# Kernel optimization log

Measured on AMD Instinct MI355X. Metric: run time of the kernel, lower is better.

## Reference

```python
import jax, jax.numpy as jnp
from jax import lax
import numpy as np


D_MODEL = 2048
BATCH = 2
SEQ = 8192
DEPTH = 4

A_WIDTH = D_MODEL // 2
A_HEADS = 8
A_HEAD_DIM = A_WIDTH // A_HEADS
CONV_WIDTH = 4
LRU_C = 8.0
B_HEADS = 4
B_KEY_WIDTH = D_MODEL // 4
B_VAL_WIDTH = D_MODEL // 2
B_DK = B_KEY_WIDTH // B_HEADS
B_DV = B_VAL_WIDTH // B_HEADS
B_RANK = 16
GATE_NORMALIZER = 16.0
C_HEADS = 8
C_EXPAND = 128
C_KEY_WIDTH = C_HEADS * C_EXPAND
C_VAL_WIDTH = D_MODEL // 2
C_DV = C_VAL_WIDTH // C_HEADS
N_BRANCH = 3
CHUNK = 64
D_FF = 5632
EPS = 1e-6
EXP_CLIP = 80.0

IN_SPLITS = (A_WIDTH, A_WIDTH,
             B_KEY_WIDTH, B_KEY_WIDTH, B_VAL_WIDTH, B_VAL_WIDTH,
             B_RANK,
             C_KEY_WIDTH, C_KEY_WIDTH, C_VAL_WIDTH, C_VAL_WIDTH,
             N_BRANCH * D_MODEL)
IN_WIDTH = sum(IN_SPLITS)


def rms_norm(x, g):
    xf = x.astype(jnp.float32)
    y = xf * lax.rsqrt(jnp.mean(xf * xf, axis=-1, keepdims=True) + EPS)
    return (y * g.astype(jnp.float32)).astype(x.dtype)


def head_rms_norm(o, g):
    return o * lax.rsqrt(jnp.mean(o * o, axis=-1, keepdims=True) + EPS) * g.astype(jnp.float32)


def swiglu(h, w_gate, w_up, w_down):
    return (jax.nn.silu(h @ w_gate) * (h @ w_up)) @ w_down


def causal_depthwise_conv(x, w, b):
    s = x.shape[1]
    xp = jnp.pad(x, ((0, 0), (CONV_WIDTH - 1, 0), (0, 0)))
    out = b
    for k in range(CONV_WIDTH):
        out = out + xp[:, k:k + s] * w[k]
    return out


def rg_lru(x, w_a, b_a, w_x, b_x, lam):
    bsz, s, w = x.shape
    f32 = jnp.float32
    xf = x.astype(f32)
    xh = xf.reshape(bsz, s, A_HEADS, A_HEAD_DIM)
    r = jax.nn.sigmoid(jnp.einsum('bshi,hij->bshj', xh, w_a.astype(f32)).reshape(bsz, s, w) + b_a.astype(f32))
    i = jax.nn.sigmoid(jnp.einsum('bshi,hij->bshj', xh, w_x.astype(f32)).reshape(bsz, s, w) + b_x.astype(f32))
    log_a = -LRU_C * r * jax.nn.softplus(-lam.astype(f32))
    a = jnp.exp(log_a)
    u = jnp.sqrt(-jnp.expm1(2.0 * log_a)) * (i * xf)

    def combine(left, right):
        a1, b1 = left
        a2, b2 = right
        return a1 * a2, a2 * b1 + b2

    _, h = lax.associative_scan(combine, (a, u), axis=1)
    return h.astype(x.dtype)


def chunked_gated_linear_attention(q, k, v, log_f):
    bsz, s, h, dk = q.shape
    dv = v.shape[-1]
    n = s // CHUNK

    def to_chunks(t):
        return t.reshape(bsz, n, CHUNK, h, t.shape[-1]).transpose(1, 0, 3, 2, 4)

    causal = jnp.tril(jnp.ones((CHUNK, CHUNK), dtype=bool))[:, :, None]

    def step(state, inp):
        qc, kc, vc, gc = inp
        b = jnp.cumsum(gc, axis=2)
        diff = b[:, :, :, None, :] - b[:, :, None, :, :]
        decay = jnp.where(causal, jnp.exp(jnp.where(causal, diff, 0.0)), 0.0)
        scores = jnp.einsum('bhid,bhjd,bhijd->bhij', qc, kc, decay)
        o = (jnp.einsum('bhij,bhjv->bhiv', scores, vc)
             + jnp.einsum('bhid,bhdv->bhiv', qc * jnp.exp(b), state))
        b_last = b[:, :, -1:, :]
        state = (state * jnp.exp(b_last[:, :, 0, :, None])
                 + jnp.einsum('bhjd,bhjv->bhdv', kc * jnp.exp(b_last - b), vc))
        return state, o

    s0 = jnp.zeros((bsz, h, dk, dv), jnp.float32)
    _, o = lax.scan(step, s0, (to_chunks(q), to_chunks(k), to_chunks(v), to_chunks(log_f)))
    return o.transpose(1, 0, 3, 2, 4).reshape(bsz, s, h, dv)


def token_mixing(h, lb, w_in, conv_w, conv_b, lru_w_a, lru_b_a, lru_w_x, lru_b_x, lru_lambda,
                 gla_w2, gla_b2, gla_norm_g, hgrn_norm_g, w_br_a, w_br_b, w_br_c, w_out):
    bsz, s, _ = h.shape
    f32 = jnp.float32
    offsets = np.cumsum(IN_SPLITS)[:-1].tolist()
    (a_x, a_gate, b_q, b_k, b_v, b_g, b_lr,
     c_q, c_f, c_i, c_g, merge) = jnp.split(h @ w_in, offsets, axis=-1)

    a_conv = causal_depthwise_conv(a_x, conv_w, conv_b)
    y_a = jax.nn.gelu(a_gate) * rg_lru(a_conv, lru_w_a, lru_b_a, lru_w_x, lru_b_x, lru_lambda)

    q_b = b_q.astype(f32).reshape(bsz, s, B_HEADS, B_DK) * (B_DK ** -0.5)
    k_b = b_k.astype(f32).reshape(bsz, s, B_HEADS, B_DK)
    v_b = b_v.astype(f32).reshape(bsz, s, B_HEADS, B_DV)
    log_alpha = jax.nn.log_sigmoid((b_lr @ gla_w2 + gla_b2).astype(f32)) / GATE_NORMALIZER
    o_b = chunked_gated_linear_attention(q_b, k_b, v_b, log_alpha.reshape(bsz, s, B_HEADS, B_DK))
    y_b = (head_rms_norm(o_b, gla_norm_g).reshape(bsz, s, B_VAL_WIDTH)
           * jax.nn.silu(b_g.astype(f32))).astype(h.dtype)

    q_c = jax.nn.silu(c_q.astype(f32)).reshape(bsz, s, C_HEADS, C_EXPAND)
    f_logit = c_f.astype(f32)
    log_f = jax.nn.log_sigmoid(f_logit) + jnp.log1p(lb * jnp.exp(jnp.minimum(-f_logit, EXP_CLIP)))
    k_c = (1.0 - lb) * jax.nn.sigmoid(-f_logit)
    o_c = chunked_gated_linear_attention(
        q_c, k_c.reshape(bsz, s, C_HEADS, C_EXPAND),
        c_i.astype(f32).reshape(bsz, s, C_HEADS, C_DV), log_f.reshape(bsz, s, C_HEADS, C_EXPAND))
    y_c = (head_rms_norm(o_c, hgrn_norm_g).reshape(bsz, s, C_VAL_WIDTH)
           * jax.nn.sigmoid(c_g.astype(f32))).astype(h.dtype)

    g_a, g_b, g_c = jnp.split(jax.nn.sigmoid(merge), N_BRANCH, axis=-1)
    merged = g_a * (y_a @ w_br_a) + g_b * (y_b @ w_br_b) + g_c * (y_c @ w_br_c)
    return merged @ w_out


def setup_inputs(seed: int = 0) -> dict:
    key = jax.random.key(seed)
    ks = jax.random.split(key, 32)
    f32 = jnp.float32

    def w(k, shape, fan_in):
        return jax.random.normal(k, shape, f32) * (fan_in ** -0.5)

    def gain(k, shape):
        return 1.0 + 0.02 * jax.random.normal(k, shape, f32)

    def bias(k, shape):
        return 0.02 * jax.random.normal(k, shape, f32)

    L = DEPTH
    u = jax.random.uniform(ks[14], (L, A_WIDTH), f32, 0.9, 0.999)
    a0 = u ** (1.0 / LRU_C)
    lru_lambda = jnp.log(a0) - jnp.log1p(-a0)
    return {
        'x': jax.random.normal(ks[0], (BATCH, SEQ, D_MODEL), f32),
        'ffn1_pre_g': gain(ks[1], (L, D_MODEL)),
        'ffn1_w_gate': w(ks[2], (L, D_MODEL, D_FF), D_MODEL),
        'ffn1_w_up': w(ks[3], (L, D_MODEL, D_FF), D_MODEL),
        'ffn1_w_down': w(ks[4], (L, D_FF, D_MODEL), D_FF),
        'ffn1_post_g': gain(ks[5], (L, D_MODEL)),
        'mix_pre_g': gain(ks[6], (L, D_MODEL)),
        'w_in': w(ks[7], (L, D_MODEL, IN_WIDTH), D_MODEL),
        'conv_w': w(ks[8], (L, CONV_WIDTH, A_WIDTH), CONV_WIDTH),
        'conv_b': bias(ks[9], (L, A_WIDTH)),
        'lru_w_a': w(ks[10], (L, A_HEADS, A_HEAD_DIM, A_HEAD_DIM), A_HEAD_DIM),
        'lru_b_a': bias(ks[11], (L, A_WIDTH)),
        'lru_w_x': w(ks[12], (L, A_HEADS, A_HEAD_DIM, A_HEAD_DIM), A_HEAD_DIM),
        'lru_b_x': bias(ks[13], (L, A_WIDTH)),
        'lru_lambda': lru_lambda,
        'gla_w2': w(ks[15], (L, B_RANK, B_KEY_WIDTH), B_RANK),
        'gla_b2': bias(ks[16], (L, B_KEY_WIDTH)),
        'gla_norm_g': gain(ks[17], (L, B_DV)),
        'hgrn_lb_logits': jax.random.normal(ks[18], (L, C_KEY_WIDTH), f32),
        'hgrn_norm_g': gain(ks[19], (L, C_DV)),
        'w_br_a': w(ks[20], (L, A_WIDTH, D_MODEL), A_WIDTH),
        'w_br_b': w(ks[21], (L, B_VAL_WIDTH, D_MODEL), B_VAL_WIDTH),
        'w_br_c': w(ks[22], (L, C_VAL_WIDTH, D_MODEL), C_VAL_WIDTH),
        'w_out': w(ks[23], (L, D_MODEL, D_MODEL), D_MODEL),
        'mix_post_g': gain(ks[24], (L, D_MODEL)),
        'ffn2_pre_g': gain(ks[25], (L, D_MODEL)),
        'ffn2_w_gate': w(ks[26], (L, D_MODEL, D_FF), D_MODEL),
        'ffn2_w_up': w(ks[27], (L, D_MODEL, D_FF), D_MODEL),
        'ffn2_w_down': w(ks[28], (L, D_FF, D_MODEL), D_FF),
        'ffn2_post_g': gain(ks[29], (L, D_MODEL)),
    }


def reference(x, ffn1_pre_g, ffn1_w_gate, ffn1_w_up, ffn1_w_down, ffn1_post_g,
              mix_pre_g, w_in, conv_w, conv_b, lru_w_a, lru_b_a, lru_w_x, lru_b_x, lru_lambda,
              gla_w2, gla_b2, gla_norm_g, hgrn_lb_logits, hgrn_norm_g,
              w_br_a, w_br_b, w_br_c, w_out, mix_post_g,
              ffn2_pre_g, ffn2_w_gate, ffn2_w_up, ffn2_w_down, ffn2_post_g):
    lb_p = jax.nn.softmax(hgrn_lb_logits.astype(jnp.float32), axis=0)
    lb_all = jnp.cumsum(lb_p, axis=0) - lb_p[0:1]
    for l in range(DEPTH):
        x = x + 0.5 * rms_norm(swiglu(rms_norm(x, ffn1_pre_g[l]), ffn1_w_gate[l], ffn1_w_up[l],
                                      ffn1_w_down[l]), ffn1_post_g[l])
        mixed = token_mixing(rms_norm(x, mix_pre_g[l]), lb_all[l], w_in[l], conv_w[l], conv_b[l],
                             lru_w_a[l], lru_b_a[l], lru_w_x[l], lru_b_x[l], lru_lambda[l],
                             gla_w2[l], gla_b2[l], gla_norm_g[l], hgrn_norm_g[l],
                             w_br_a[l], w_br_b[l], w_br_c[l], w_out[l])
        x = x + rms_norm(mixed, mix_post_g[l])
        x = x + 0.5 * rms_norm(swiglu(rms_norm(x, ffn2_pre_g[l]), ffn2_w_gate[l], ffn2_w_up[l],
                                      ffn2_w_down[l]), ffn2_post_g[l])
    return x
```

## Files before the change

kernel.hip:

```cpp
#include <hip/hip_runtime.h>
#include <cstdio>
#include <cstdint>
#ifndef FP8_S0
#define FP8_S0 5
#endif
#ifndef FP8_F2_S0
#define FP8_F2_S0 5
#endif
#ifndef G8_L0
#define G8_L0 1
#endif
#ifndef LRUA_G
#define LRUA_G 5
#endif
#ifndef LRUC_G
#define LRUC_G 6
#endif
#ifndef REP_M2
#define REP_M2 1
#endif
#ifndef REP_M4
#define REP_M4 1
#endif
#ifndef REP_M5
#define REP_M5 1
#endif
#ifndef REP_M6
#define REP_M6 1
#endif
#ifndef REP_F1
#define REP_F1 1
#endif
#ifndef REP_F2
#define REP_F2 1
#endif
#ifndef REP_M1
#define REP_M1 1
#endif
#ifndef REP_M3
#define REP_M3 1
#endif
#ifndef REP_M7
#define REP_M7 1
#endif
#ifndef REP_M8
#define REP_M8 1
#endif
#ifndef REP_P0
#define REP_P0 1
#endif
#ifndef REP_LAG
#define REP_LAG 1
#endif
#ifndef REP_LAH
#define REP_LAH 1
#endif
#ifndef GEMM_SP2
#define GEMM_SP2 true
#endif
#ifndef GEMM_ALIGN
#define GEMM_ALIGN true
#endif
#ifndef PROBE_SECOND
#define PROBE_SECOND 0
#endif
#ifndef REP_RP
#define REP_RP 1
#endif
namespace pg8 {
#define PG8_LAS __attribute__((address_space(3)))
typedef unsigned short bf16_t;
typedef short bf16x8 __attribute__((ext_vector_type(8)));
typedef float f32x4 __attribute__((ext_vector_type(4)));
typedef unsigned u32x4 __attribute__((ext_vector_type(4)));
constexpr int BM = 256, BK = 64, HALF = 128, HTB = HALF * BK * 2  , STAGE_BYTES = 8 * HTB, NXCD = 8, WGM = 8;

__host__ __device__ __forceinline__ int lds_byte(int r, int c) { const int st = (r >> 4) * 2 + (c >> 5), rr = r & 15, cc = c & 31, ob = rr * 64 + cc * 2; return st * 1024 + (ob ^ (((ob >> 9) & 1) << 5)); }
__host__ __device__ __forceinline__ void stage_rc(int b, int& R, int& C) { const int st = b / 1024, sb = b % 1024, swz = sb ^ (((sb >> 9) & 1) << 5); R = (st >> 1) * 16 + swz / 64; C = (st & 1) * 32 + (swz % 64) / 2; }
__host__ __device__ __forceinline__ int perm32(int rho) { const int n = rho >> 4, i = rho & 15; return 8 * (i >> 2) + 4 * n + (i & 3); }

struct Unit { int pm, pn, seg; };
struct Gemm { const bf16_t* A; const bf16_t* Bt; int M, N, K, lda; };

struct StaticOrder {
    int nM, nN, nwg, G, c;
    __host__ __device__ void init(int M, int N, int G_, int c_) { nM = M / BM; nN = N / BM; nwg = nM * nN; G = G_; c = c_; }
    __host__ __device__ __forceinline__ bool next(int i, Unit& u) const {
        const long L = (long)i * G + c; if (L >= nwg) return false;
        int wgid = (int)L; { const int q = nwg / NXCD, r = nwg % NXCD, xcd = wgid % NXCD, off = wgid / NXCD; wgid = (xcd < r ? xcd * (q + 1) : r * (q + 1) + (xcd - r) * q) + off; }
        const int nig = WGM * nN, gid = wgid / nig, fm = gid * WGM, gsz = (nM - fm) < WGM ? (nM - fm) : WGM;
        u.pm = fm + ((wgid % nig) % gsz); u.pn = (wgid % nig) / gsz; u.seg = 0; return true;
    }
    __device__ __forceinline__ const char* pa(const Gemm& g, const Unit& u, size_t tstep) const { return (const char*)g.A + (size_t)u.pm * tstep; }
    __device__ __forceinline__ const char* pb(const Gemm& g, const Unit& u, size_t tstep) const { return (const char*)g.Bt + (size_t)u.pn * tstep; }
    __device__ __forceinline__ void a_ready(const Unit&) const {}
    __device__ __forceinline__ void done(const Unit&) const {}
};

typedef float f32x2c __attribute__((ext_vector_type(2))); typedef __bf16 bf16x2c __attribute__((ext_vector_type(2)));
__device__ __forceinline__ unsigned cvt_pk_bf16(float lo, float hi) { f32x2c v = {lo, hi}; bf16x2c b = __builtin_convertvector(v, bf16x2c); return __builtin_bit_cast(unsigned, b); }
typedef float f32x2 __attribute__((ext_vector_type(2)));
__device__ __forceinline__ float bf_lo(unsigned w) { return __uint_as_float(w << 16); }
__device__ __forceinline__ float bf_hi(unsigned w) { return __uint_as_float(w & 0xffff0000u); }
__device__ __forceinline__ float sigmoidf_fast(float x) { return __builtin_amdgcn_rcpf(1.0f + __builtin_amdgcn_exp2f(-1.44269504089f * x)); }
typedef unsigned u32x2 __attribute__((ext_vector_type(2)));

struct EpiF32 {
    static constexpr bool PERM = false, AFTER_DRAIN = false, SEGMENTED = false;
    float* C; int ldc;
    __device__ __forceinline__ void operator()(const f32x4 (&acc)[2][2][4][2], const Unit& u, int wr, int wc, int fr, int fq) const {
        const int row0 = u.pm * BM + wr * 64 + fr, col0 = u.pn * BM + wc * 32 + 4 * fq;
#pragma unroll
        for (int ai = 0; ai < 2; ++ai)
#pragma unroll
            for (int m = 0; m < 4; ++m) { float* rowp = C + (size_t)(row0 + ai * HALF + m * 16) * ldc + col0;
#pragma unroll
                for (int bj = 0; bj < 2; ++bj)
#pragma unroll
                    for (int n = 0; n < 2; ++n) *(f32x4*)(rowp + bj * HALF + n * 16) = acc[ai][bj][m][n]; }
    }
};
struct EpiRawBf16 {
    static constexpr bool PERM = true, AFTER_DRAIN = false, SEGMENTED = false;
    bf16_t* O; int ldc;
    __device__ __forceinline__ void operator()(const f32x4 (&acc)[2][2][4][2], const Unit& u, int wr, int wc, int fr, int fq) const {
        const int row0 = u.pm * BM + wr * 64 + fr, col0 = u.pn * BM + wc * 32 + 8 * fq;
#pragma unroll
        for (int ai = 0; ai < 2; ++ai)
#pragma unroll
            for (int m = 0; m < 4; ++m) { bf16_t* rowp = O + (size_t)(row0 + ai * HALF + m * 16) * ldc + col0;
#pragma unroll
                for (int bj = 0; bj < 2; ++bj) { const f32x4 v0 = acc[ai][bj][m][0], v1 = acc[ai][bj][m][1];
                    u32x4 w; w.x = cvt_pk_bf16(v0[0], v0[1]); w.y = cvt_pk_bf16(v0[2], v0[3]); w.z = cvt_pk_bf16(v1[0], v1[1]); w.w = cvt_pk_bf16(v1[2], v1[3]);
                    *(u32x4*)(rowp + bj * HALF) = w; } }
    }
};
struct EpiWin {
    static constexpr bool PERM = true, AFTER_DRAIN = false, SEGMENTED = false;
    bf16_t* O; int ldc; const float* lb;
    __device__ __forceinline__ void operator()(const f32x4 (&acc)[2][2][4][2], const Unit& u, int wr, int wc, int fr, int fq) const {
        const int row0 = u.pm * BM + wr * 64 + fr, colt = wc * 32 + 8 * fq;
        const int kind = (u.pn == 8 || u.pn == 9) ? 1 : ((u.pn >= 20 && u.pn < 24) ? 2 : ((u.pn >= 24 && u.pn < 28) ? 3 : 0));
        float lbv[2][8];
#pragma unroll
        for (int bj = 0; bj < 2; ++bj)
#pragma unroll
            for (int k = 0; k < 8; ++k) lbv[bj][k] = kind == 3 ? lb[(u.pn - 24) * BM + bj * HALF + colt + k] : 0.f;
#pragma unroll
        for (int ai = 0; ai < 2; ++ai)
#pragma unroll
            for (int m = 0; m < 4; ++m) { const size_t row = (size_t)(row0 + ai * HALF + m * 16);
#pragma unroll
                for (int bj = 0; bj < 2; ++bj) { const f32x4 v0 = acc[ai][bj][m][0], v1 = acc[ai][bj][m][1];
                    f32x4 x0 = v0, x1 = v1;
                    if (kind == 1) { x0 = x0 * 0.08838834764831845f; x1 = x1 * 0.08838834764831845f; }
                    else if (kind == 2) {
#pragma unroll
                        for (int j = 0; j < 4; ++j) { x0[j] = x0[j] * sigmoidf_fast(x0[j]); x1[j] = x1[j] * sigmoidf_fast(x1[j]); } }
                    else if (kind == 3) {
#pragma unroll
                        for (int j = 0; j < 4; ++j) { const float la = lbv[bj][j], lc = lbv[bj][4 + j];
                            x0[j] = 0.69314718056f * __builtin_amdgcn_logf(la + (1.0f - la) * sigmoidf_fast(x0[j])); x1[j] = 0.69314718056f * __builtin_amdgcn_logf(lc + (1.0f - lc) * sigmoidf_fast(x1[j])); } }
                    u32x4 w; w.x = cvt_pk_bf16(x0[0], x0[1]); w.y = cvt_pk_bf16(x0[2], x0[3]); w.z = cvt_pk_bf16(x1[0], x1[1]); w.w = cvt_pk_bf16(x1[2], x1[3]);
                    *(u32x4*)(O + row * ldc + u.pn * BM + colt + bj * HALF) = w; } }
    }
};
struct EpiWinGate {
    static constexpr bool PERM = true, AFTER_DRAIN = false, SEGMENTED = false;
    unsigned char* Q; float sc;
    __device__ __forceinline__ void operator()(const f32x4 (&acc)[2][2][4][2], const Unit& u, int wr, int wc, int fr, int fq) const {
        const int row0 = u.pm * BM + wr * 64 + fr, colt = wc * 32 + 8 * fq;
#pragma unroll
        for (int ai = 0; ai < 2; ++ai)
#pragma unroll
            for (int m = 0; m < 4; ++m) { const size_t row = (size_t)(row0 + ai * HALF + m * 16);
#pragma unroll
                for (int bj = 0; bj < 2; ++bj) { const f32x4 v0 = acc[ai][bj][m][0] * sc, v1 = acc[ai][bj][m][1] * sc; unsigned q[8];
#pragma unroll
                    for (int j = 0; j < 4; ++j) { const float s0 = 255.0f * __builtin_amdgcn_rcpf(1.0f + __builtin_amdgcn_exp2f(-1.44269504089f * __builtin_amdgcn_fmed3f(v0[j], -30.f, 30.f))) + 0.5f,
                                                              s1 = 255.0f * __builtin_amdgcn_rcpf(1.0f + __builtin_amdgcn_exp2f(-1.44269504089f * __builtin_amdgcn_fmed3f(v1[j], -30.f, 30.f))) + 0.5f;
                        q[j] = (unsigned)__builtin_amdgcn_fmed3f(s0, 1.0f, 255.0f); q[4 + j] = (unsigned)__builtin_amdgcn_fmed3f(s1, 1.0f, 255.0f); }
                    u32x2 w; w.x = q[0] | (q[1] << 8) | (q[2] << 16) | (q[3] << 24); w.y = q[4] | (q[5] << 8) | (q[6] << 16) | (q[7] << 24);
                    *(u32x2*)(Q + row * 6144 + u.pn * BM + colt + bj * HALF) = w; } }
    }
};
struct EpiWinFull {
    static constexpr bool PERM = true, AFTER_DRAIN = false, SEGMENTED = false;
    bf16_t* O; int ldc; unsigned char* Q; const float* lb;
    __device__ __forceinline__ void operator()(const f32x4 (&acc)[2][2][4][2], const Unit& u, int wr, int wc, int fr, int fq) const {
        const int row0 = u.pm * BM + wr * 64 + fr, colt = wc * 32 + 8 * fq; const bool gate = u.pn >= 36;
        const int kind = (u.pn == 8 || u.pn == 9) ? 1 : ((u.pn >= 20 && u.pn < 24) ? 2 : ((u.pn >= 24 && u.pn < 28) ? 3 : 0));
        float lbv[2][8];
#pragma unroll
        for (int bj = 0; bj < 2; ++bj)
#pragma unroll
            for (int k = 0; k < 8; ++k) lbv[bj][k] = kind == 3 ? lb[(u.pn - 24) * BM + bj * HALF + colt + k] : 0.f;
#pragma unroll
        for (int ai = 0; ai < 2; ++ai)
#pragma unroll
            for (int m = 0; m < 4; ++m) { const size_t row = (size_t)(row0 + ai * HALF + m * 16);
#pragma unroll
                for (int bj = 0; bj < 2; ++bj) { const f32x4 v0 = acc[ai][bj][m][0], v1 = acc[ai][bj][m][1];
                    if (gate) { unsigned q[8];
#pragma unroll
                        for (int j = 0; j < 4; ++j) { const float s0 = 255.0f * __builtin_amdgcn_rcpf(1.0f + __builtin_amdgcn_exp2f(-1.44269504089f * __builtin_amdgcn_fmed3f(v0[j], -30.f, 30.f))) + 0.5f,
                                                                  s1 = 255.0f * __builtin_amdgcn_rcpf(1.0f + __builtin_amdgcn_exp2f(-1.44269504089f * __builtin_amdgcn_fmed3f(v1[j], -30.f, 30.f))) + 0.5f;
                            q[j] = (unsigned)__builtin_amdgcn_fmed3f(s0, 1.0f, 255.0f); q[4 + j] = (unsigned)__builtin_amdgcn_fmed3f(s1, 1.0f, 255.0f); }
                        u32x2 w; w.x = q[0] | (q[1] << 8) | (q[2] << 16) | (q[3] << 24); w.y = q[4] | (q[5] << 8) | (q[6] << 16) | (q[7] << 24);
                        *(u32x2*)(Q + row * 6144 + (u.pn - 36) * BM + colt + bj * HALF) = w; }
                    else { f32x4 x0 = v0, x1 = v1;
                        if (kind == 1) { x0 = x0 * 0.08838834764831845f; x1 = x1 * 0.08838834764831845f; }
                        else if (kind == 2) {
#pragma unroll
                            for (int j = 0; j < 4; ++j) { x0[j] = x0[j] * sigmoidf_fast(x0[j]); x1[j] = x1[j] * sigmoidf_fast(x1[j]); } }
                        else if (kind == 3) {
#pragma unroll
                            for (int j = 0; j < 4; ++j) { const float la = lbv[bj][j], lc = lbv[bj][4 + j];
                                x0[j] = 0.69314718056f * __builtin_amdgcn_logf(la + (1.0f - la) * sigmoidf_fast(x0[j])); x1[j] = 0.69314718056f * __builtin_amdgcn_logf(lc + (1.0f - lc) * sigmoidf_fast(x1[j])); } }
                        u32x4 w; w.x = cvt_pk_bf16(x0[0], x0[1]); w.y = cvt_pk_bf16(x0[2], x0[3]); w.z = cvt_pk_bf16(x1[0], x1[1]); w.w = cvt_pk_bf16(x1[2], x1[3]);
                        *(u32x4*)(O + row * ldc + u.pn * BM + colt + bj * HALF) = w; } } }
    }
};
struct EpiGate8 {
    static constexpr bool PERM = true, AFTER_DRAIN = false, SEGMENTED = false;
    unsigned char* Q; const float* ba; const float* bx;
    __device__ __forceinline__ void operator()(const f32x4 (&acc)[2][2][4][2], const Unit& u, int wr, int wc, int fr, int fq) const {
        const int row0 = u.pm * BM + wr * 64 + fr, colt = wc * 32 + 8 * fq, ch = u.pn * HALF + colt;
        float b[2][8];
#pragma unroll
        for (int k = 0; k < 8; ++k) { b[0][k] = ba[ch + k]; b[1][k] = bx[ch + k]; }
#pragma unroll
        for (int ai = 0; ai < 2; ++ai)
#pragma unroll
            for (int m = 0; m < 4; ++m) { unsigned char* rowp = Q + (size_t)(row0 + ai * HALF + m * 16) * 2048 + u.pn * BM + colt;
#pragma unroll
                for (int bj = 0; bj < 2; ++bj) { const f32x4 v0 = acc[ai][bj][m][0], v1 = acc[ai][bj][m][1]; unsigned q[8];
#pragma unroll
                    for (int j = 0; j < 4; ++j) { q[j] = (unsigned)(255.0f * sigmoidf_fast(v0[j] + b[bj][j]) + 0.5f); q[4 + j] = (unsigned)(255.0f * sigmoidf_fast(v1[j] + b[bj][4 + j]) + 0.5f); }
                    u32x2 w; w.x = q[0] | (q[1] << 8) | (q[2] << 16) | (q[3] << 24); w.y = q[4] | (q[5] << 8) | (q[6] << 16) | (q[7] << 24);
                    *(u32x2*)(rowp + bj * HALF) = w; } }
    }
};
struct EpiSwiGLU {
    static constexpr bool PERM = true, AFTER_DRAIN = false, SEGMENTED = false;
    bf16_t* O; int ldc; PG8_LAS unsigned* mx;
    __device__ __forceinline__ void operator()(const f32x4 (&acc)[2][2][4][2], const Unit& u, int wr, int wc, int fr, int fq) const {
        const int row0 = u.pm * BM + wr * 64 + fr, col0 = u.pn * HALF + wc * 32 + 8 * fq;
        float lm = 0.f;
#pragma unroll
        for (int ai = 0; ai < 2; ++ai)
#pragma unroll
            for (int m = 0; m < 4; ++m) { bf16_t* rowp = O + (size_t)(row0 + ai * HALF + m * 16) * ldc + col0;
                float r[8];
#pragma unroll
                for (int n = 0; n < 2; ++n)
#pragma unroll
                    for (int j = 0; j < 4; ++j) { const float g = acc[ai][0][m][n][j], up = acc[ai][1][m][n][j]; r[n * 4 + j] = g * sigmoidf_fast(g) * up; }
                if (mx) {
#pragma unroll
                    for (int k = 0; k < 8; ++k) lm = fmaxf(lm, fabsf(r[k])); }
                u32x4 w; w.x = cvt_pk_bf16(r[0], r[1]); w.y = cvt_pk_bf16(r[2], r[3]); w.z = cvt_pk_bf16(r[4], r[5]); w.w = cvt_pk_bf16(r[6], r[7]);
                *(u32x4*)rowp = w; }
        if (mx) {
#pragma unroll
            for (int o = 1; o < 64; o <<= 1) lm = fmaxf(lm, __shfl_xor(lm, o));
            if ((fr | fq) == 0) __hip_atomic_fetch_max(mx, __float_as_uint(lm), __ATOMIC_RELAXED, __HIP_MEMORY_SCOPE_WORKGROUP);
            asm volatile("s_waitcnt lgkmcnt(0)" ::: "memory"); }
    }
};
__device__ __forceinline__ unsigned cvt_pk4_fp8(float a, float b, float c, float d) { int w = 0; w = __builtin_amdgcn_cvt_pk_fp8_f32(a, b, w, false); w = __builtin_amdgcn_cvt_pk_fp8_f32(c, d, w, true); return (unsigned)w; }
struct EpiSwiGLU8 {
    static constexpr bool PERM = true, AFTER_DRAIN = false, SEGMENTED = false;
    bf16_t* O; int ldc; float sc; unsigned char* O8; float s8; PG8_LAS unsigned* mx;
    __device__ __forceinline__ void operator()(const f32x4 (&acc)[2][2][4][2], const Unit& u, int wr, int wc, int fr, int fq) const {
        const int row0 = u.pm * BM + wr * 64 + fr, col0 = u.pn * HALF + wc * 32 + 8 * fq;
        float lm = 0.f;
#pragma unroll
        for (int ai = 0; ai < 2; ++ai)
#pragma unroll
            for (int m = 0; m < 4; ++m) { const size_t ro = (size_t)(row0 + ai * HALF + m * 16) * ldc + col0;
                float r[8];
#pragma unroll
                for (int n = 0; n < 2; ++n)
#pragma unroll
                    for (int j = 0; j < 4; ++j) { const float g = acc[ai][0][m][n][j] * sc, up = acc[ai][1][m][n][j] * sc; r[n * 4 + j] = g * sigmoidf_fast(g) * up; }
#pragma unroll
                for (int k = 0; k < 8; ++k) lm = fmaxf(lm, fabsf(r[k]));
                if (O8) {
#pragma unroll
                    for (int k = 0; k < 8; ++k) r[k] = __builtin_amdgcn_fmed3f(r[k] * s8, -448.0f, 448.0f);
                    u32x2 w; w.x = cvt_pk4_fp8(r[0], r[1], r[2], r[3]); w.y = cvt_pk4_fp8(r[4], r[5], r[6], r[7]); *(u32x2*)(O8 + ro) = w; }
                else {
                    u32x4 w; w.x = cvt_pk_bf16(r[0], r[1]); w.y = cvt_pk_bf16(r[2], r[3]); w.z = cvt_pk_bf16(r[4], r[5]); w.w = cvt_pk_bf16(r[6], r[7]);
                    *(u32x4*)(O + ro) = w; } }
        if (mx) {
#pragma unroll
            for (int o = 1; o < 64; o <<= 1) lm = fmaxf(lm, __shfl_xor(lm, o));
            if ((fr | fq) == 0) __hip_atomic_fetch_max(mx, __float_as_uint(lm), __ATOMIC_RELAXED, __HIP_MEMORY_SCOPE_WORKGROUP);
            asm volatile("s_waitcnt lgkmcnt(0)" ::: "memory"); }
    }
};
struct EpiRaw8 {
    static constexpr bool PERM = true, AFTER_DRAIN = false, SEGMENTED = false;
    bf16_t* O; int ldc; float sc;
    __device__ __forceinline__ void operator()(const f32x4 (&acc)[2][2][4][2], const Unit& u, int wr, int wc, int fr, int fq) const {
        const int row0 = u.pm * BM + wr * 64 + fr, col0 = u.pn * BM + wc * 32 + 8 * fq;
#pragma unroll
        for (int ai = 0; ai < 2; ++ai)
#pragma unroll
            for (int m = 0; m < 4; ++m) { bf16_t* rowp = O + (size_t)(row0 + ai * HALF + m * 16) * ldc + col0;
#pragma unroll
                for (int bj = 0; bj < 2; ++bj) { const f32x4 v0 = acc[ai][bj][m][0] * sc, v1 = acc[ai][bj][m][1] * sc;
                    u32x4 w; w.x = cvt_pk_bf16(v0[0], v0[1]); w.y = cvt_pk_bf16(v0[2], v0[3]); w.z = cvt_pk_bf16(v1[0], v1[1]); w.w = cvt_pk_bf16(v1[2], v1[3]);
                    *(u32x4*)(rowp + bj * HALF) = w; } }
    }
};
struct GateOrder : StaticOrder {
    __device__ __forceinline__ const char* pa(const Gemm& g, const Unit& u, size_t tstep) const { return (const char*)g.A + (size_t)(u.pn >> 1) * 512 + (size_t)u.pm * tstep; }
};
struct BranchOrder : StaticOrder {
    size_t astride, bstride;
    __device__ __forceinline__ bool next(int i, Unit& u) const { const int ti = i / 3, sg = i - 3 * ti; if (!StaticOrder::next(ti, u)) return false; u.seg = sg; return true; }
    __device__ __forceinline__ const char* pa(const Gemm& g, const Unit& u, size_t tstep) const { return (const char*)g.A + (size_t)u.seg * astride + (size_t)u.pm * tstep; }
    __device__ __forceinline__ const char* pb(const Gemm& g, const Unit& u, size_t tstep) const { return (const char*)g.Bt + (size_t)u.seg * bstride + (size_t)u.pn * tstep; }
};
__device__ __forceinline__ float ub0(unsigned w) { return (float)(w & 0xFFu); }
__device__ __forceinline__ float ub1(unsigned w) { return (float)((w >> 8) & 0xFFu); }
__device__ __forceinline__ float ub2(unsigned w) { return (float)((w >> 16) & 0xFFu); }
__device__ __forceinline__ float ub3(unsigned w) { return (float)(w >> 24); }
struct EpiBranchFused {
    static constexpr bool PERM = true, AFTER_DRAIN = false, SEGMENTED = true;
    const unsigned char* Q; bf16_t* MO; int ld;
    __device__ __forceinline__ void operator()(f32x4 (&acc)[2][2][4][2], const Unit& u, int wr, int wc, int fr, int fq) const {
        const int row0 = u.pm * BM + wr * 64 + fr, col0 = u.pn * BM + wc * 32 + 8 * fq; const int sg = u.seg; const bool fin = sg == 2;
        const unsigned char* qn = Q + (size_t)row0 * 6144 + sg * 2048 + col0; const unsigned char* qd = fin ? qn : qn + 2048;
        u32x2 gn[2][4][2], gd[2][4][2];
#define BR_LOAD(ai_) do { _Pragma("unroll") for (int m = 0; m < 4; ++m) _Pragma("unroll") for (int bj = 0; bj < 2; ++bj) { const size_t go = (size_t)((ai_) * HALF + m * 16) * 6144 + bj * HALF; \
            gn[ai_][m][bj] = *(const u32x2*)(qn + go); gd[ai_][m][bj] = *(const u32x2*)(qd + go); } } while (0)
        BR_LOAD(0); BR_LOAD(1);
#pragma unroll
        for (int ai = 0; ai < 2; ++ai) {
#pragma unroll
            for (int m = 0; m < 4; ++m)
#pragma unroll
                for (int bj = 0; bj < 2; ++bj) { const u32x2 a = gn[ai][m][bj], d = gd[ai][m][bj];
                    const float an[8] = {ub0(a.x), ub1(a.x), ub2(a.x), ub3(a.x), ub0(a.y), ub1(a.y), ub2(a.y), ub3(a.y)};
                    const float dn[8] = {ub0(d.x), ub1(d.x), ub2(d.x), ub3(d.x), ub0(d.y), ub1(d.y), ub2(d.y), ub3(d.y)};
                    float f[8];
#pragma unroll
                    for (int k = 0; k < 8; ++k) { const float rd = __builtin_amdgcn_rcpf(dn[k]); f[k] = an[k] * (fin ? (1.0f / 255.0f) : rd); }
                    f32x4 v0 = acc[ai][bj][m][0], v1 = acc[ai][bj][m][1];
                    v0[0] *= f[0]; v0[1] *= f[1]; v0[2] *= f[2]; v0[3] *= f[3]; v1[0] *= f[4]; v1[1] *= f[5]; v1[2] *= f[6]; v1[3] *= f[7];
                    acc[ai][bj][m][0] = v0; acc[ai][bj][m][1] = v1;
                    if (fin) { u32x4 w; w.x = cvt_pk_bf16(v0[0], v0[1]); w.y = cvt_pk_bf16(v0[2], v0[3]); w.z = cvt_pk_bf16(v1[0], v1[1]); w.w = cvt_pk_bf16(v1[2], v1[3]);
                        *(u32x4*)(MO + (size_t)(row0 + ai * HALF + m * 16) * ld + col0 + bj * HALF) = w; } }
        }
#undef BR_LOAD
    }
};

typedef int i32x4 __attribute__((ext_vector_type(4))); typedef int i32x8 __attribute__((ext_vector_type(8)));
__device__ __forceinline__ i32x8 cat8(const bf16x8 a, const bf16x8 b) { const i32x4 x = __builtin_bit_cast(i32x4, a), y = __builtin_bit_cast(i32x4, b); return __builtin_shufflevector(x, y, 0, 1, 2, 3, 4, 5, 6, 7); }
__device__ __forceinline__ void mfma_fp8_acc(f32x4& acc, const i32x8 b, const i32x8 a) { asm volatile("v_mfma_f32_16x16x128_f8f6f4 %0, %1, %2, %0" : "+v"(acc) : "v"(b), "v"(a)); }
template <class Epi, class Sched, bool ALIGN_EPI = false, bool SP2 = false, int LDA = 0  , bool FP8 = false>
__device__ __forceinline__ void gemm_phase(PG8_LAS unsigned char* lds, const Gemm g, const Sched& S, const Epi& E) {
    int tid_l = threadIdx.x; asm volatile("" : "+v"(tid_l)); const int tid = tid_l, wid = __builtin_amdgcn_readfirstlane(tid >> 6), lane = tid & 63, wr = wid >> 2, wc = wid & 3, fr = lane & 15, fq = lane >> 4;
    const int K = g.K, nt = K / BK;
    unsigned voffA[2], voffB[2];
#pragma unroll
    for (int i = 0; i < 2; ++i) { int R, C; stage_rc(tid * 16 + i * 8192, R, C); const int Rb = Epi::PERM ? ((R & ~31) + perm32(R & 31)) : R;
        voffA[i] = (unsigned)(R * (LDA ? LDA : K) + C) * 2u; voffB[i] = (unsigned)(Rb * K + C) * 2u; }
    const size_t kstep = (size_t)(BK * 2);
    const size_t hstepB = (size_t)HALF * K * 2, hstepA = LDA ? (size_t)HALF * LDA * 2 : hstepB;
    const size_t tstepA = 2 * hstepA, tstepB = 2 * hstepB;
    const unsigned ldsw = (unsigned)wid * 1024u;
    const int aoff = lds_byte(wr * 64 + fr, fq * 8), boff = lds_byte(wc * 32 + fr, fq * 8);
#define PG8_SA(b, h) (((b) * 2 + (h)) * HTB)
#define PG8_SB(b, h) ((4 + (b) * 2 + (h)) * HTB)
#define PG8_STAGE(bufoff, gbase, voff) do { _Pragma("unroll") for (int _i = 0; _i < 2; ++_i) \
        __builtin_amdgcn_global_load_lds((const unsigned*)((const char*)(gbase) + (voff)[_i]), (PG8_LAS unsigned*)(lds + (bufoff) + ldsw + _i * 8192), 16, 0, 0); } while (0)
#define PG8_LDA(dst, b, h) do { _Pragma("unroll") for (int m = 0; m < 4; ++m) _Pragma("unroll") for (int k = 0; k < 2; ++k) dst[m][k] = *(const PG8_LAS bf16x8*)(lds + PG8_SA(b, h) + aoff + m * 2048 + k * 1024); } while (0)
#define PG8_LDB(dst, b, h) do { _Pragma("unroll") for (int n = 0; n < 2; ++n) _Pragma("unroll") for (int k = 0; k < 2; ++k) dst[n][k] = *(const PG8_LAS bf16x8*)(lds + PG8_SB(b, h) + boff + n * 2048 + k * 1024); } while (0)
#define PG8_MMA(ai, bj, At, Bt) do { __builtin_amdgcn_s_setprio(1); _Pragma("unroll") for (int m = 0; m < 4; ++m) _Pragma("unroll") for (int n = 0; n < 2; ++n) { \
        if constexpr (FP8) mfma_fp8_acc(acc[ai][bj][m][n], cat8(Bt[n][0], Bt[n][1]), cat8(At[m][0], At[m][1])); \
        else { _Pragma("unroll") for (int k = 0; k < 2; ++k) acc[ai][bj][m][n] = __builtin_amdgcn_mfma_f32_16x16x32_bf16(Bt[n][k], At[m][k], acc[ai][bj][m][n], 0, 0, 0); } } __builtin_amdgcn_s_setprio(0); } while (0)
#define PG8_WAIT_V(n) asm volatile("s_waitcnt vmcnt(" #n ")" ::: "memory")
#define PG8_WAIT_L(n) asm volatile("s_waitcnt lgkmcnt(" #n ")" ::: "memory")
#define PG8_BAR __builtin_amdgcn_s_barrier()
#define PG8_SCHED __builtin_amdgcn_sched_barrier(0)
    Unit cur, nxt; int ui = 0;
    if (!S.next(0, cur)) return;
    f32x4 acc[2][2][4][2];
#pragma unroll
    for (int a = 0; a < 2; ++a)
#pragma unroll
        for (int b = 0; b < 2; ++b)
#pragma unroll
            for (int m = 0; m < 4; ++m)
#pragma unroll
                for (int n = 0; n < 2; ++n) acc[a][b][m][n] = (f32x4){0.f, 0.f, 0.f, 0.f};
    bf16x8 At[4][2], B0[2][2], B1[2][2];
    const char* cA = S.pa(g, cur, tstepA); const char* cB = S.pb(g, cur, tstepB);
    S.a_ready(cur);
    if constexpr (SP2) {
        PG8_STAGE(PG8_SB(0, 0), cB, voffB); PG8_STAGE(PG8_SB(0, 1), cB + hstepB, voffB); PG8_STAGE(PG8_SA(0, 0), cA, voffA); PG8_STAGE(PG8_SA(0, 1), cA + hstepA, voffA);
        if (wr == 1) PG8_BAR;
        PG8_WAIT_V(2); PG8_BAR;
        PG8_STAGE(PG8_SB(1, 0), cB + kstep, voffB); PG8_STAGE(PG8_SA(1, 0), cA + kstep, voffA); PG8_STAGE(PG8_SB(1, 1), cB + hstepB + kstep, voffB);
        PG8_WAIT_V(6); PG8_BAR;
    } else {
        PG8_STAGE(PG8_SB(0, 0), cB, voffB); PG8_STAGE(PG8_SA(0, 0), cA, voffA); PG8_STAGE(PG8_SB(0, 1), cB + hstepB, voffB); PG8_STAGE(PG8_SA(0, 1), cA + hstepA, voffA);
        if (wr == 1) PG8_BAR;
        PG8_WAIT_V(4); PG8_BAR;
        PG8_STAGE(PG8_SB(1, 0), cB + kstep, voffB); PG8_STAGE(PG8_SA(1, 0), cA + kstep, voffA); PG8_STAGE(PG8_SB(1, 1), cB + hstepB + kstep, voffB);
        PG8_WAIT_V(6); PG8_BAR;
    }
    for (;;) {
        const bool has_next = S.next(ui + 1, nxt);
        const char* nA = has_next ? S.pa(g, nxt, tstepA) : cA; const char* nB = has_next ? S.pb(g, nxt, tstepB) : cB;
        for (int t = 0; t < nt; t += 2) {
            const bool last = (t == nt - 2);
            const char* a1 = cA + (size_t)(t + 1) * kstep;
            const char* a2 = last ? nA : cA + (size_t)(t + 2) * kstep; const char* b2 = last ? nB : cB + (size_t)(t + 2) * kstep;
            const char* a3 = a2 + kstep; const char* b3 = b2 + kstep;
            if (last && has_next) S.a_ready(nxt);
            if constexpr (SP2) {
            PG8_LDB(B0, 0, 0); PG8_LDB(B1, 0, 1); PG8_SCHED; PG8_LDA(At, 0, 0); PG8_STAGE(PG8_SA(1, 1), a1 + hstepA, voffA);
            PG8_WAIT_V(8); PG8_WAIT_L(0); PG8_BAR; PG8_MMA(0, 0, At, B0); PG8_MMA(0, 1, At, B1); PG8_BAR; PG8_SCHED;
            PG8_LDA(At, 0, 1); PG8_STAGE(PG8_SB(0, 0), b2, voffB); PG8_STAGE(PG8_SB(0, 1), b2 + hstepB, voffB); PG8_STAGE(PG8_SA(0, 0), a2, voffA);
            PG8_WAIT_V(8); PG8_WAIT_L(0); PG8_BAR; PG8_MMA(1, 0, At, B0); PG8_MMA(1, 1, At, B1); PG8_BAR; PG8_SCHED;
            PG8_LDB(B0, 1, 0); PG8_LDB(B1, 1, 1); PG8_SCHED; PG8_LDA(At, 1, 0); PG8_STAGE(PG8_SA(0, 1), a2 + hstepA, voffA);
            PG8_WAIT_V(8); PG8_WAIT_L(0); PG8_BAR; PG8_MMA(0, 0, At, B0); PG8_MMA(0, 1, At, B1); PG8_BAR; PG8_SCHED;
            PG8_LDA(At, 1, 1); PG8_STAGE(PG8_SB(1, 0), b3, voffB); PG8_STAGE(PG8_SB(1, 1), b3 + hstepB, voffB); PG8_STAGE(PG8_SA(1, 0), a3, voffA);
            PG8_WAIT_V(8); PG8_WAIT_L(0); PG8_BAR; PG8_MMA(1, 0, At, B0); PG8_MMA(1, 1, At, B1); PG8_BAR; PG8_SCHED;
            } else {
            PG8_LDB(B0, 0, 0); PG8_SCHED; PG8_LDA(At, 0, 0); PG8_STAGE(PG8_SA(1, 1), a1 + hstepA, voffA);
            PG8_WAIT_L(8); PG8_BAR; PG8_WAIT_L(0); PG8_MMA(0, 0, At, B0); PG8_BAR; PG8_SCHED;
            PG8_LDB(B1, 0, 1); PG8_STAGE(PG8_SB(0, 0), b2, voffB);
            PG8_BAR; PG8_WAIT_L(0); PG8_MMA(0, 1, At, B1); PG8_BAR;
            PG8_LDA(At, 0, 1); PG8_STAGE(PG8_SA(0, 0), a2, voffA);
            PG8_BAR; PG8_WAIT_L(0); PG8_MMA(1, 0, At, B0); PG8_BAR; PG8_SCHED;
            PG8_STAGE(PG8_SB(0, 1), b2 + hstepB, voffB);
            PG8_WAIT_V(6); PG8_BAR; PG8_MMA(1, 1, At, B1); PG8_BAR;
            PG8_LDB(B0, 1, 0); PG8_SCHED; PG8_LDA(At, 1, 0); PG8_STAGE(PG8_SA(0, 1), a2 + hstepA, voffA);
            PG8_WAIT_L(8); PG8_BAR; PG8_WAIT_L(0); PG8_MMA(0, 0, At, B0); PG8_BAR; PG8_SCHED;
            PG8_LDB(B1, 1, 1); PG8_STAGE(PG8_SB(1, 0), b3, voffB);
            PG8_BAR; PG8_WAIT_L(0); PG8_MMA(0, 1, At, B1); PG8_BAR;
            PG8_LDA(At, 1, 1); PG8_STAGE(PG8_SA(1, 0), a3, voffA);
            PG8_BAR; PG8_WAIT_L(0); PG8_MMA(1, 0, At, B0); PG8_BAR; PG8_SCHED;
            PG8_STAGE(PG8_SB(1, 1), b3 + hstepB, voffB);
            PG8_WAIT_V(6); PG8_BAR; PG8_MMA(1, 1, At, B1); PG8_BAR;
            }
        }
        if constexpr (ALIGN_EPI) { if (wr == 0) PG8_BAR; }
        if constexpr (FP8) asm volatile("s_nop 15\n\ts_nop 15" ::: "memory");
        if constexpr (!Epi::AFTER_DRAIN) { E(acc, cur, wr, wc, fr, fq); S.done(cur); }
        if (!has_next) break;
        if (!Epi::SEGMENTED || cur.seg == 2)
#pragma unroll
        for (int a = 0; a < 2; ++a)
#pragma unroll
            for (int b = 0; b < 2; ++b)
#pragma unroll
                for (int m = 0; m < 4; ++m)
#pragma unroll
                    for (int n = 0; n < 2; ++n) acc[a][b][m][n] = (f32x4){0.f, 0.f, 0.f, 0.f};
        cur = nxt; cA = nA; cB = nB; ++ui;
        if constexpr (ALIGN_EPI) { if (wr == 1) PG8_BAR; }
    }
    PG8_WAIT_V(0);
    if constexpr (!ALIGN_EPI) { if (wr == 0) PG8_BAR; }
    PG8_BAR;
    if constexpr (Epi::AFTER_DRAIN) { E.fused(acc, cur, wr, wc, fr, fq, lds, wid, lane); S.done(cur); }
#undef PG8_SA
#undef PG8_SB
#undef PG8_STAGE
#undef PG8_LDA
#undef PG8_LDB
#undef PG8_MMA
#undef PG8_WAIT_V
#undef PG8_WAIT_L
#undef PG8_BAR
#undef PG8_SCHED
}
}

constexpr int NWAVES = 8;
constexpr int M = 16384, D = 2048, FF = 5632, SEQ = 8192, NL = 4;
constexpr int IN_W = 15376, NIN = 15360, PW = 9216;
constexpr int P_AX = 0, P_AG = 1024, P_BQ = 2048, P_BK = 2560, P_BV = 3072, P_BG = 4096, P_CQ = 5120, P_CF = 6144, P_CI = 7168, P_CG = 8192, P_MG = 9216;
#ifndef H_PITCH
#define H_PITCH 2048
#endif
constexpr int HP = H_PITCH;
constexpr float EPS = 1e-6f;
constexpr size_t MiB = 1u << 20;
constexpr size_t WS_CTL = 0, CTL_ZERO_BYTES = 1 * MiB;
constexpr size_t WS_LB = 1 * MiB;
constexpr size_t WS_CA = 2 * MiB, WS_CH = 3 * MiB, WS_HIN = 4 * MiB, WS_LDT = 5 * MiB;
constexpr size_t WS_W = 8 * MiB, WL_STRIDE = 217 * MiB;
constexpr size_t WL_GU1 = 0, WL_D1 = 44 * MiB, WL_IN = 66 * MiB, WL_GT = 127 * MiB, WL_BR = 131 * MiB, WL_OUT = 143 * MiB, WL_GU2 = 151 * MiB, WL_D2 = 195 * MiB;
constexpr size_t WS_MGQ = (1068 + 288) * MiB;
constexpr size_t WS_XH = 940 * MiB, WS_XL = 1004 * MiB;
constexpr size_t WS_H = 876 * MiB, WS_Y = (1068 + 256) * MiB  , WS_P = 1068 * MiB, WS_YA = 1556 * MiB, WS_YB = 1588 * MiB, WS_YC = 1620 * MiB, WS_XC = 1652 * MiB, WS_GT = 1684 * MiB, WS_MG = 1748 * MiB, WS_SLOC = 1812 * MiB, WS_GG = 1844 * MiB, WS_SIN = 1876 * MiB, WS_END = 1908 * MiB;
static_assert(WS_W + 4 * WL_STRIDE <= WS_H && WS_P + (size_t)M * PW * 2 <= WS_YA, "ws map");
constexpr int CW_TMO = 0, CW_CODE = 1, CW_WMAX = 64  , CW_SMAX = CW_WMAX + 16  , CW_BAR = 4096;
constexpr size_t WS_H8 = 1036 * MiB;
constexpr int RING_OFF = 0, RING_BYTES = 131072;
constexpr int LDSCTL_OFF = 149504, MISC_OFF = LDSCTL_OFF + 320;
constexpr int LDS_BYTES = 155648;

#define GAS __attribute__((address_space(1)))
#define LAS __attribute__((address_space(3)))
typedef unsigned short bf16;
typedef unsigned v4u __attribute__((ext_vector_type(4)));
typedef unsigned v2u __attribute__((ext_vector_type(2)));
typedef float f32x4 __attribute__((ext_vector_type(4)));
typedef float f32x2 __attribute__((ext_vector_type(2)));
typedef GAS unsigned gu32;
static_assert(FP8_F2_S0 >= FP8_S0 && FP8_F2_S0 >= 1 && FP8_S0 <= 2 * NL, "fp8 down GEMM: its input comes from an fp8 gate|up step; the half-step before it collects max |ACT|");
__host__ __device__ constexpr int SL_GU(int s) { return 4 + s - FP8_S0; }
__host__ __device__ constexpr int SL_DN(int s) { return 4 + (2 * NL - FP8_S0) + (s - FP8_F2_S0); }
__host__ __device__ constexpr int SL_ACT(int s) { return 4 + (2 * NL - FP8_S0) + (2 * NL - FP8_F2_S0) + (s - FP8_F2_S0); }
static_assert(SL_ACT(2 * NL) <= 16, "control-word slots");
#define RLX_AGENT __ATOMIC_RELAXED, __HIP_MEMORY_SCOPE_AGENT
#define LDS_WAIT() asm volatile("s_waitcnt lgkmcnt(0)" ::: "memory")
#define VM_WAIT() asm volatile("s_waitcnt vmcnt(0)" ::: "memory")
typedef float f32x2_t __attribute__((ext_vector_type(2))); typedef __bf16 bf16x2_t __attribute__((ext_vector_type(2)));
__device__ __forceinline__ unsigned pk2(float lo, float hi) { f32x2_t v = {lo, hi}; bf16x2_t b = __builtin_convertvector(v, bf16x2_t); return __builtin_bit_cast(unsigned, b); }
__device__ __forceinline__ unsigned f2bf(float f) { return pk2(f, 0.f) & 0xffffu; }
__device__ __forceinline__ float bf2f(unsigned short b) { return __uint_as_float(((unsigned)b) << 16); }
__device__ __forceinline__ float blo(unsigned w) { return __uint_as_float(w << 16); }
__device__ __forceinline__ float bhi(unsigned w) { return __uint_as_float(w & 0xffff0000u); }
__device__ __forceinline__ float fexp(float x) { return __builtin_amdgcn_exp2f(1.44269504089f * x); }
__device__ __forceinline__ float flog(float x) { return 0.69314718056f * __builtin_amdgcn_logf(x); }
__device__ __forceinline__ float frcp(float x) { return __builtin_amdgcn_rcpf(x); }
__device__ __forceinline__ float sigm(float x) { return frcp(1.0f + __builtin_amdgcn_exp2f(-1.44269504089f * x)); }
__device__ __forceinline__ float log_sigm(float x) { return fminf(x, 0.f) - flog(1.0f + fexp(-fabsf(x))); }
__device__ __forceinline__ float gelu_tanh(float x) { const float u = 0.7978845608028654f * (x + 0.044715f * x * x * x); const float t = 1.0f - 2.0f * frcp(fexp(2.0f * u) + 1.0f); return 0.5f * x * (1.0f + t); }
__device__ __forceinline__ float neg_expm1(float x, float ex) { const float ser = -x * (1.0f + x * (0.5f + x * (0.16666667f + x * (0.041666668f + x * 0.0083333338f)))); return x > -0.1f ? ser : 1.0f - ex; }

#define XB_TMO      128
#define XB_XCNT(j)  (256  + 64 * (j))
#define XB_XSUB(j)  (1280 + 64 * (j))
#define XB_XGEN(j)  (2304 + 64 * (j))
#define XB_TOP      3328
#define XB_TOPGEN   3392
#define XCD_BAR_WORDS 3456
#define XB_SPIN_CAP (1u << 18)

__device__ __forceinline__ unsigned xb_ld(unsigned* p)              { return __hip_atomic_load(p, __ATOMIC_RELAXED, __HIP_MEMORY_SCOPE_AGENT); }
__device__ __forceinline__ unsigned xb_add(unsigned* p, unsigned v) { return __hip_atomic_fetch_add(p, v, __ATOMIC_RELAXED, __HIP_MEMORY_SCOPE_AGENT); }
__device__ __forceinline__ unsigned xb_xcc_id() { return (unsigned)__builtin_amdgcn_s_getreg((3 << 11) | 20) & 0xFu; }
#define XB_SPIN(cond, bar) do { unsigned _sp = 0; while (cond) { __builtin_amdgcn_s_sleep(1); \
    if ((++_sp & 255u) == 0u) { if (xb_ld(&(bar)[XB_TMO])) break; if (_sp > XB_SPIN_CAP) { atomicAdd(&(bar)[XB_TMO], 1u); break; } } } } while (0)

struct XcdBarrier {
    unsigned* bar; unsigned x;
    volatile LAS unsigned* st;
};

__device__ __forceinline__ XcdBarrier xcd_barrier_post(unsigned* bar, volatile LAS unsigned* st) {
    XcdBarrier b; b.bar = bar; b.x = xb_xcc_id(); b.st = st;
    if (threadIdx.x == 0) (void)xb_add(&bar[XB_XCNT(b.x)], 1u);
    return b;
}
__device__ __forceinline__ void xcd_barrier_complete(unsigned* bar, unsigned x, unsigned& nloc, unsigned& nx) {
    const unsigned G = gridDim.x * gridDim.y * gridDim.z;
    unsigned sum, cnt, mine, sp = 0u;
    for (;;) {
        sum = 0u; cnt = 0u; mine = 0u;
#pragma unroll
        for (unsigned j = 0; j < 16; ++j) { const unsigned c = xb_ld(&bar[XB_XCNT(j)]); sum += c; cnt += (c > 0u) ? 1u : 0u; mine = (j == x) ? c : mine; }
        if (sum == G) break;
        __builtin_amdgcn_s_sleep(1);
        if ((++sp & 255u) == 0u) { if (xb_ld(&bar[XB_TMO])) break; if (sp > XB_SPIN_CAP) { atomicAdd(&bar[XB_TMO], 1u); break; } }
    }
    nloc = mine > 0u ? mine : 1u; nx = cnt > 0u ? cnt : 1u;
}

__device__ __forceinline__ void xcd_barrier(const XcdBarrier& b) {
    asm volatile("s_waitcnt vmcnt(0)" ::: "memory");
    __syncthreads();
    if (threadIdx.x == 0) {
        unsigned* bar = b.bar;
        __builtin_amdgcn_s_waitcnt(0);
        unsigned nloc = b.st[0], nx = b.st[1];
        if (nloc == 0u) { xcd_barrier_complete(bar, b.x, nloc, nx); b.st[0] = nloc; b.st[1] = nx; }
        const unsigned old = xb_add(&bar[XB_XSUB(b.x)], 1u);
        const unsigned gen = old / nloc;
        if (old + 1u == (gen + 1u) * nloc) {
            __builtin_amdgcn_fence(__ATOMIC_RELEASE, "agent");
            asm volatile("s_waitcnt vmcnt(0)" ::: "memory");
            const unsigned og = xb_add(&bar[XB_TOP], 1u);
            const unsigned tg = og / nx;
            if (og + 1u == (tg + 1u) * nx) xb_add(&bar[XB_TOPGEN], 1u);
            else XB_SPIN(xb_ld(&bar[XB_TOPGEN]) == tg, bar);
            __builtin_amdgcn_fence(__ATOMIC_ACQUIRE, "agent");
            xb_add(&bar[XB_XGEN(b.x)], 1u);
            asm volatile("s_waitcnt vmcnt(0)" ::: "memory");
        } else {
            XB_SPIN(xb_ld(&bar[XB_XGEN(b.x)]) == gen, bar);
            __builtin_amdgcn_fence(__ATOMIC_ACQUIRE, "agent");
            asm volatile("s_waitcnt vmcnt(0)" ::: "memory");
        }
    }
    __syncthreads();
}

struct Args { const float* in[30]; float* out; unsigned char* ws; int ph_lo, ph_hi; };
struct Frame {
    LAS unsigned char* lds;
    volatile LAS unsigned* MISC;
    gu32* ctl;
    int tid, lane, wave, vcu, G, bx;
};
__device__ __forceinline__ float wave_sum(float v) {
#pragma unroll
    for (int o = 1; o < 64; o <<= 1) v += __shfl_xor(v, o);
    return v;
}
__device__ __forceinline__ unsigned pk4_fp8(float a, float b, float c, float d) { int w = 0; w = __builtin_amdgcn_cvt_pk_fp8_f32(a, b, w, false); w = __builtin_amdgcn_cvt_pk_fp8_f32(c, d, w, true); return (unsigned)w; }
__device__ __forceinline__ float pow2_floor(float t) { return __uint_as_float(__float_as_uint(t) & 0x7F800000u); }
__device__ __forceinline__ float fp8_scale(float amax) { return pow2_floor(fminf(440.0f / fmaxf(amax, 1e-30f), 1.0e12f)); }
#ifndef FP8_HEAD
#define FP8_HEAD 8.0f
#endif
__device__ __forceinline__ bool wscale_ok(const unsigned char* ws, int slot) { const gu32* c = (const gu32*)(ws + WS_CTL);
    return __uint_as_float(c[CW_WMAX + slot]) * fp8_scale(FP8_HEAD * __uint_as_float(c[CW_SMAX + slot])) <= 448.0f; }
__device__ __forceinline__ float wscale(const unsigned char* ws, int slot) { const gu32* c = (const gu32*)(ws + WS_CTL);
    const float amax = __uint_as_float(c[CW_WMAX + slot]), s0 = fp8_scale(FP8_HEAD * __uint_as_float(c[CW_SMAX + slot])); return amax * s0 <= 448.0f ? s0 : fp8_scale(amax); }
__device__ __forceinline__ float h8_scale(const float* g, int ln) {
    float gm = 0.f;
#pragma unroll
    for (int j = 0; j < 4; ++j) { const f32x4 a = ((const GAS f32x4*)g)[2 * (64 * j + ln)], b = ((const GAS f32x4*)g)[2 * (64 * j + ln) + 1];
        gm = fmaxf(gm, fmaxf(fmaxf(fmaxf(fabsf(a.x), fabsf(a.y)), fmaxf(fabsf(a.z), fabsf(a.w))), fmaxf(fmaxf(fabsf(b.x), fabsf(b.y)), fmaxf(fabsf(b.z), fabsf(b.w))))); }
#pragma unroll
    for (int o = 1; o < 64; o <<= 1) gm = fmaxf(gm, __shfl_xor(gm, o));
    return fp8_scale(45.2548339959f * gm);
}
template <int MAP> __device__ __forceinline__ int dest_row(int n) {
    if (MAP == 1) return 256 * (n >> 7) + (n & 127);
    if (MAP == 2) return 256 * (n >> 7) + 128 + (n & 127);
    if (MAP == 3) return n < 5120 ? n : (n < 5136 ? 15360 + (n - 5120) : n - 16);
    if (MAP == 5) return n < 5120 ? n : (n < 5136 ? 15360 + (n - 5120) : n - 16);
    if (MAP == 4) return n - 9232;
    return n;
}
template <int MAP> __device__ __forceinline__ void p0_item(const float* W, int K, int N, bf16* WT, LAS float* scr, int item, int lane) {
    const int nblk = (N + 31) / 32, kb = item / nblk, nb = item % nblk, k0 = 64 * kb, n0 = 32 * nb;
    const int nn = n0 + (lane & 31); const bool okr = nn < N;
#pragma unroll
    for (int i = 0; i < 32; ++i) { const int kk = 2 * i + (lane >> 5); scr[kk * 33 + (lane & 31)] = okr ? W[(size_t)(k0 + kk) * N + nn] : 0.f; }
    LDS_WAIT(); asm volatile("" ::: "memory");
    const int c = lane & 7;
#pragma unroll
    for (int j = 0; j < 4; ++j) { const int n = (lane >> 3) + 8 * j; const LAS float* s = scr + (8 * c) * 33 + n;
        v4u o; o.x = pk2(s[0 * 33], s[1 * 33]); o.y = pk2(s[2 * 33], s[3 * 33]); o.z = pk2(s[4 * 33], s[5 * 33]); o.w = pk2(s[6 * 33], s[7 * 33]);
        if (n0 + n < N && !(MAP == 3 && n0 + n >= 9232)) __builtin_nontemporal_store(o, (GAS v4u*)(WT + (size_t)dest_row<MAP>(n0 + n) * K + k0 + 8 * c)); }
    LDS_WAIT(); asm volatile("" ::: "memory");
}
__device__ __forceinline__ float p0_absmax_item(const float* W, int K, int N, int item, int lane, int nmin) {
    (void)K; const int nblk = (N + 31) / 32, kb = item / nblk, nb = item % nblk, k0 = 64 * kb, n0 = 32 * nb;
    const int nn = n0 + (lane & 31); const bool okr = nn < N && nn >= nmin;
    float m = 0.f;
#pragma unroll
    for (int i = 0; i < 32; ++i) { const int kk = 2 * i + (lane >> 5); m = fmaxf(m, fabsf(okr ? W[(size_t)(k0 + kk) * N + nn] : 0.f)); }
    return m;
}
template <int MAP> __device__ __forceinline__ float p0_item8(const float* W, int K, int N, unsigned char* W8, LAS float* scr, int item, int lane, float sW) {
    const int nblk = (N + 31) / 32, kb = item / nblk, nb = item % nblk, k0 = 64 * kb, n0 = 32 * nb;
    const int nn = n0 + (lane & 31); const bool okr = nn < N;
    float mx = 0.f; const bool cnt = !(MAP == 4 && nn < 9232);
#pragma unroll
    for (int i = 0; i < 32; ++i) { const int kk = 2 * i + (lane >> 5); const float v = okr ? W[(size_t)(k0 + kk) * N + nn] : 0.f; scr[kk * 33 + (lane & 31)] = v; mx = fmaxf(mx, cnt ? fabsf(v) : 0.f); }
    LDS_WAIT(); asm volatile("" ::: "memory");
    const int c = lane & 7;
#pragma unroll
    for (int j = 0; j < 4; ++j) { const int n = (lane >> 3) + 8 * j; const LAS float* s = scr + (8 * c) * 33 + n;
        v2u o; o.x = pk4_fp8(s[0 * 33] * sW, s[1 * 33] * sW, s[2 * 33] * sW, s[3 * 33] * sW); o.y = pk4_fp8(s[4 * 33] * sW, s[5 * 33] * sW, s[6 * 33] * sW, s[7 * 33] * sW);
        if (n0 + n < N && !(MAP == 4 && n0 + n < 9232)) __builtin_nontemporal_store(o, (GAS v2u*)(W8 + (size_t)dest_row<MAP>(n0 + n) * K + k0 + 8 * c)); }
    LDS_WAIT(); asm volatile("" ::: "memory");
    return mx;
}
constexpr int NBLK_IN = (IN_W + 31) / 32, MG_N0 = IN_W - 6144  , MG_NB0 = MG_N0 / 32, I_MG = (D / 64) * (NBLK_IN - MG_NB0);
constexpr size_t WL_IN8 = 40 * MiB;
constexpr int I_GATE = (D / 64) * (FF / 32), I_DOWN = (FF / 64) * (D / 32), I_IN = (D / 64) * ((IN_W + 31) / 32), I_BR = (1024 / 64) * (D / 32), I_OUT = (D / 64) * (D / 32);
constexpr int I_LAYER = 2 * (2 * I_GATE + I_DOWN) + I_IN + 3 * I_BR + I_OUT;

__device__ __forceinline__ void x_pack8(const f32x4 va, const f32x4 vb, v4u& hi, v2u& lo) {
    unsigned r[8];
#pragma unroll
    for (int k = 0; k < 4; ++k) { const float fa = va[k], fb = vb[k]; const unsigned ua = __float_as_uint(fa), ub = __float_as_uint(fb);
        r[k] = (ua + 0x7Fu + ((ua >> 8) & 1u)) >> 8; r[4 + k] = (ub + 0x7Fu + ((ub >> 8) & 1u)) >> 8; }
    hi.x = (r[0] >> 8) | ((r[1] >> 8) << 16); hi.y = (r[2] >> 8) | ((r[3] >> 8) << 16); hi.z = (r[4] >> 8) | ((r[5] >> 8) << 16); hi.w = (r[6] >> 8) | ((r[7] >> 8) << 16);
    lo.x = (r[0] & 0xFFu) | ((r[1] & 0xFFu) << 8) | ((r[2] & 0xFFu) << 16) | (r[3] << 24); lo.y = (r[4] & 0xFFu) | ((r[5] & 0xFFu) << 8) | ((r[6] & 0xFFu) << 16) | (r[7] << 24);
}
__device__ __forceinline__ f32x4 x_unpack4(const unsigned h0, const unsigned h1, const unsigned lo) {
    f32x4 v; v.x = __uint_as_float((h0 << 16) | ((lo & 0xFFu) << 8)); v.y = __uint_as_float((h0 & 0xFFFF0000u) | (lo & 0xFF00u));
    v.z = __uint_as_float((h1 << 16) | ((lo >> 8) & 0xFF00u)); v.w = __uint_as_float((h1 & 0xFFFF0000u) | ((lo >> 16) & 0xFF00u)); return v;
}
__device__ __forceinline__ f32x4 bf4(const unsigned a, const unsigned b) { return (f32x4){blo(a), bhi(a), blo(b), bhi(b)}; }
__device__ __forceinline__ void rowpass(const Frame& F, const float* xin32, const unsigned short* xih, const unsigned char* xil, const bf16* Y, float* xo32, unsigned short* xoh, unsigned char* xol,
                                        const float* gpost, float scale, const float* gpre, bf16* H, unsigned char* H8 = nullptr) {
    const int gw = F.vcu * NWAVES + F.wave, NGW = F.G * NWAVES, ln = F.lane;
    const float s8 = H8 ? h8_scale(gpre, ln) : 0.f;
    f32x4 gq[8];
#pragma unroll
    for (int j = 0; j < 4; ++j) { gq[2 * j] = Y ? ((const GAS f32x4*)gpost)[2 * (64 * j + ln)] : (f32x4){0.f, 0.f, 0.f, 0.f}; gq[2 * j + 1] = Y ? ((const GAS f32x4*)gpost)[2 * (64 * j + ln) + 1] : (f32x4){0.f, 0.f, 0.f, 0.f}; }
    for (int m = gw; m < M; m += 2 * NGW) {
        const int m1 = m + NGW;
        f32x4 x0[8], x1[8];
        if (xin32) { const GAS f32x4* xr0 = (const GAS f32x4*)(xin32 + (size_t)m * D) + 2 * ln; const GAS f32x4* xr1 = (const GAS f32x4*)(xin32 + (size_t)m1 * D) + 2 * ln;
#pragma unroll
            for (int j = 0; j < 4; ++j) { x0[2 * j] = xr0[128 * j]; x0[2 * j + 1] = xr0[128 * j + 1]; x1[2 * j] = xr1[128 * j]; x1[2 * j + 1] = xr1[128 * j + 1]; } }
        else { const GAS v4u* h0 = (const GAS v4u*)(xih + (size_t)m * D) + ln; const GAS v4u* h1 = (const GAS v4u*)(xih + (size_t)m1 * D) + ln;
            const GAS v2u* l0 = (const GAS v2u*)(xil + (size_t)m * D) + ln; const GAS v2u* l1 = (const GAS v2u*)(xil + (size_t)m1 * D) + ln;
            v4u a0[4], a1[4]; v2u b0[4], b1[4];
#pragma unroll
            for (int j = 0; j < 4; ++j) { a0[j] = __builtin_nontemporal_load(h0 + 64 * j); a1[j] = __builtin_nontemporal_load(h1 + 64 * j); b0[j] = __builtin_nontemporal_load(l0 + 64 * j); b1[j] = __builtin_nontemporal_load(l1 + 64 * j); }
#pragma unroll
            for (int j = 0; j < 4; ++j) { x0[2 * j] = x_unpack4(a0[j].x, a0[j].y, b0[j].x); x0[2 * j + 1] = x_unpack4(a0[j].z, a0[j].w, b0[j].y); x1[2 * j] = x_unpack4(a1[j].x, a1[j].y, b1[j].x); x1[2 * j + 1] = x_unpack4(a1[j].z, a1[j].w, b1[j].y); } }
        if (Y) {
            const GAS v4u* yr0 = (const GAS v4u*)(Y + (size_t)m * D) + ln; const GAS v4u* yr1 = (const GAS v4u*)(Y + (size_t)m1 * D) + ln;
            v4u y0[4], y1[4]; float s0 = 0.f, s1 = 0.f;
#pragma unroll
            for (int j = 0; j < 4; ++j) { y0[j] = __builtin_nontemporal_load(yr0 + 64 * j); y1[j] = __builtin_nontemporal_load(yr1 + 64 * j); }
#pragma unroll
            for (int j = 0; j < 4; ++j) { const f32x4 a = bf4(y0[j].x, y0[j].y), b = bf4(y0[j].z, y0[j].w), c = bf4(y1[j].x, y1[j].y), d = bf4(y1[j].z, y1[j].w);
                s0 += ((a.x * a.x + a.y * a.y) + (a.z * a.z + a.w * a.w)) + ((b.x * b.x + b.y * b.y) + (b.z * b.z + b.w * b.w));
                s1 += ((c.x * c.x + c.y * c.y) + (c.z * c.z + c.w * c.w)) + ((d.x * d.x + d.y * d.y) + (d.z * d.z + d.w * d.w)); }
#pragma unroll
            for (int o = 1; o < 64; o <<= 1) { s0 += __shfl_xor(s0, o); s1 += __shfl_xor(s1, o); }
            const float r0 = scale * rsqrtf(s0 * (1.f / D) + EPS), r1 = scale * rsqrtf(s1 * (1.f / D) + EPS);
#pragma unroll
            for (int j = 0; j < 4; ++j) { x0[2 * j] = x0[2 * j] + bf4(y0[j].x, y0[j].y) * gq[2 * j] * r0; x0[2 * j + 1] = x0[2 * j + 1] + bf4(y0[j].z, y0[j].w) * gq[2 * j + 1] * r0;
                x1[2 * j] = x1[2 * j] + bf4(y1[j].x, y1[j].y) * gq[2 * j] * r1; x1[2 * j + 1] = x1[2 * j + 1] + bf4(y1[j].z, y1[j].w) * gq[2 * j + 1] * r1; }
            if (xo32) { GAS f32x4* xo0 = (GAS f32x4*)(xo32 + (size_t)m * D) + 2 * ln; GAS f32x4* xo1 = (GAS f32x4*)(xo32 + (size_t)m1 * D) + 2 * ln;
#pragma unroll
                for (int j = 0; j < 4; ++j) { xo0[128 * j] = x0[2 * j]; xo0[128 * j + 1] = x0[2 * j + 1]; xo1[128 * j] = x1[2 * j]; xo1[128 * j + 1] = x1[2 * j + 1]; } }
            else { GAS v4u* h0 = (GAS v4u*)(xoh + (size_t)m * D) + ln; GAS v4u* h1 = (GAS v4u*)(xoh + (size_t)m1 * D) + ln;
                GAS v2u* l0 = (GAS v2u*)(xol + (size_t)m * D) + ln; GAS v2u* l1 = (GAS v2u*)(xol + (size_t)m1 * D) + ln;
#pragma unroll
                for (int j = 0; j < 4; ++j) { v4u a; v2u b; x_pack8(x0[2 * j], x0[2 * j + 1], a, b); __builtin_nontemporal_store(a, h0 + 64 * j); __builtin_nontemporal_store(b, l0 + 64 * j); x_pack8(x1[2 * j], x1[2 * j + 1], a, b); __builtin_nontemporal_store(a, h1 + 64 * j); __builtin_nontemporal_store(b, l1 + 64 * j); } }
        }
        if (H || H8) {
            float s0 = 0.f, s1 = 0.f;
#pragma unroll
            for (int j = 0; j < 8; ++j) { s0 += (x0[j].x * x0[j].x + x0[j].y * x0[j].y) + (x0[j].z * x0[j].z + x0[j].w * x0[j].w); s1 += (x1[j].x * x1[j].x + x1[j].y * x1[j].y) + (x1[j].z * x1[j].z + x1[j].w * x1[j].w); }
#pragma unroll
            for (int o = 1; o < 64; o <<= 1) { s0 += __shfl_xor(s0, o); s1 += __shfl_xor(s1, o); }
            const float r0 = rsqrtf(s0 * (1.f / D) + EPS), r1 = rsqrtf(s1 * (1.f / D) + EPS);
            GAS v4u* ho0 = (GAS v4u*)(H + (size_t)m * HP) + ln; GAS v4u* ho1 = (GAS v4u*)(H + (size_t)m1 * HP) + ln;
#pragma unroll
            for (int j = 0; j < 4; ++j) { const f32x4 ga = ((const GAS f32x4*)gpre)[2 * (64 * j + ln)], gb = ((const GAS f32x4*)gpre)[2 * (64 * j + ln) + 1];
                const f32x4 a = x0[2 * j] * ga * r0, b = x0[2 * j + 1] * gb * r0, c = x1[2 * j] * ga * r1, d = x1[2 * j + 1] * gb * r1;
                if (H) { ho0[64 * j] = (v4u){pk2(a.x, a.y), pk2(a.z, a.w), pk2(b.x, b.y), pk2(b.z, b.w)}; ho1[64 * j] = (v4u){pk2(c.x, c.y), pk2(c.z, c.w), pk2(d.x, d.y), pk2(d.z, d.w)}; }
                if (H8) { const f32x4 a8 = a * s8, b8 = b * s8, c8 = c * s8, d8 = d * s8;
                    ((GAS v2u*)(H8 + (size_t)m * D) + ln)[64 * j] = (v2u){pk4_fp8(a8.x, a8.y, a8.z, a8.w), pk4_fp8(b8.x, b8.y, b8.z, b8.w)}; ((GAS v2u*)(H8 + (size_t)m1 * D) + ln)[64 * j] = (v2u){pk4_fp8(c8.x, c8.y, c8.z, c8.w), pk4_fp8(d8.x, d8.y, d8.z, d8.w)}; } }
        }
    }
}

__device__ __forceinline__ void conv_item(const bf16* P, const float* cw, const float* cb, bf16* XC, int c8, int m0) {
    const int t0 = m0 & (SEQ - 1);
    float w[4][8], bb[8];
#pragma unroll
    for (int k = 0; k < 4; ++k) { const f32x4 a = *(const GAS f32x4*)(cw + k * 1024 + c8), b = *(const GAS f32x4*)(cw + k * 1024 + c8 + 4); w[k][0] = a.x; w[k][1] = a.y; w[k][2] = a.z; w[k][3] = a.w; w[k][4] = b.x; w[k][5] = b.y; w[k][6] = b.z; w[k][7] = b.w; }
    { const f32x4 a = *(const GAS f32x4*)(cb + c8), b = *(const GAS f32x4*)(cb + c8 + 4); bb[0] = a.x; bb[1] = a.y; bb[2] = a.z; bb[3] = a.w; bb[4] = b.x; bb[5] = b.y; bb[6] = b.z; bb[7] = b.w; }
    v4u r[19];
#pragma unroll
    for (int i = 0; i < 19; ++i) r[i] = (t0 + i - 3 >= 0) ? *(const GAS v4u*)(P + (size_t)(m0 + i - 3) * PW + P_AX + c8) : (v4u){0u, 0u, 0u, 0u};
#pragma unroll
    for (int t = 0; t < 16; ++t) { float acc[8];
#pragma unroll
        for (int e = 0; e < 8; ++e) acc[e] = bb[e];
#pragma unroll
        for (int k = 0; k < 4; ++k) { const v4u q = r[t + k];
            acc[0] += w[k][0] * blo(q.x); acc[1] += w[k][1] * bhi(q.x); acc[2] += w[k][2] * blo(q.y); acc[3] += w[k][3] * bhi(q.y); acc[4] += w[k][4] * blo(q.z); acc[5] += w[k][5] * bhi(q.z); acc[6] += w[k][6] * blo(q.w); acc[7] += w[k][7] * bhi(q.w); }
        *(GAS v4u*)(XC + (size_t)(m0 + t) * 1024 + c8) = (v4u){pk2(acc[0], acc[1]), pk2(acc[2], acc[3]), pk2(acc[4], acc[5]), pk2(acc[6], acc[7])}; }
}

constexpr int LRU_LDS = 0;
template <bool FINAL> __device__ __forceinline__ void lru_chunk_phase(const Frame& F, const unsigned char* GT, const bf16* XC, const bf16* P, const float* ba, const float* bx, const float* lam,
                                                                    float* CA, float* CH, const float* HIN, bf16* YA, int u0, int u1) {
    LAS float* XA = (LAS float*)(F.lds + LRU_LDS); LAS float* XH = XA + 2048;
    const int c4l = F.lane, part = F.wave;
    {
#pragma unroll 1
        for (int uu = u0; uu < u1; ++uu) { const int c = uu >> 2, r = uu & 3;
            const int ch = 256 * r + 4 * c4l, gc = 256 * (ch >> 7) + (ch & 127); const size_t m0 = (size_t)c * 64 + 8 * part;
            const f32x4 lm = *(const GAS f32x4*)(lam + ch);
            float sp8[4];
#pragma unroll
            for (int e = 0; e < 4; ++e) sp8[e] = (-8.0f / 255.0f) * (flog(1.0f + fexp(-fabsf(lm[e]))) + fmaxf(-lm[e], 0.f));
            float av[8][4], uv[8][4]; float A[4] = {1.f, 1.f, 1.f, 1.f}, Hs[4] = {0.f, 0.f, 0.f, 0.f};
            v2u gwv[8];
#pragma unroll
            for (int t = 0; t < 8; ++t) {
                const unsigned rw = *(const GAS unsigned*)(GT + (m0 + t) * 2048 + gc), iw = *(const GAS unsigned*)(GT + (m0 + t) * 2048 + 128 + gc); const v2u xw = *(const GAS v2u*)(XC + (m0 + t) * 1024 + ch);
                gwv[t] = FINAL ? *(const GAS v2u*)(P + (m0 + t) * PW + P_AG + ch) : (v2u){0u, 0u};
                const float rp[4] = {(float)(rw & 0xFFu), (float)((rw >> 8) & 0xFFu), (float)((rw >> 16) & 0xFFu), (float)(rw >> 24)}, ip[4] = {(float)(iw & 0xFFu), (float)((iw >> 8) & 0xFFu), (float)((iw >> 16) & 0xFFu), (float)(iw >> 24)}, xc[4] = {blo(xw.x), bhi(xw.x), blo(xw.y), bhi(xw.y)};
#pragma unroll
                for (int e = 0; e < 4; ++e) { const float la = rp[e] * sp8[e], a = fexp(la);
                    const float u = __builtin_amdgcn_sqrtf(fmaxf(neg_expm1(2.0f * la, a * a), 0.f)) * (ip[e] * xc[e] * (1.0f / 255.0f));
                    av[t][e] = a; uv[t][e] = u; A[e] *= a; Hs[e] = a * Hs[e] + u; }
            }
            *(LAS f32x4*)(XA + part * 256 + 4 * c4l) = (f32x4){A[0], A[1], A[2], A[3]}; *(LAS f32x4*)(XH + part * 256 + 4 * c4l) = (f32x4){Hs[0], Hs[1], Hs[2], Hs[3]};
            __syncthreads();
            if (!FINAL) {
                if (part == 0) { f32x4 At = (f32x4){1.f, 1.f, 1.f, 1.f}, Ht = (f32x4){0.f, 0.f, 0.f, 0.f};
#pragma unroll
                    for (int qq = 0; qq < 8; ++qq) { const f32x4 a = *(const LAS f32x4*)(XA + qq * 256 + 4 * c4l), hh = *(const LAS f32x4*)(XH + qq * 256 + 4 * c4l); Ht = a * Ht + hh; At = At * a; }
                    *(GAS f32x4*)(CA + (size_t)c * 1024 + ch) = At; *(GAS f32x4*)(CH + (size_t)c * 1024 + ch) = Ht; }
            } else {
                f32x4 h = *(const GAS f32x4*)(HIN + (size_t)c * 1024 + ch);
#pragma unroll
                for (int qq = 0; qq < 7; ++qq) if (qq < part) { const f32x4 a = *(const LAS f32x4*)(XA + qq * 256 + 4 * c4l), hh = *(const LAS f32x4*)(XH + qq * 256 + 4 * c4l); h = a * h + hh; }
#pragma unroll
                for (int t = 0; t < 8; ++t) { const v2u gw = gwv[t]; const float g[4] = {blo(gw.x), bhi(gw.x), blo(gw.y), bhi(gw.y)}; float y[4];
#pragma unroll
                    for (int e = 0; e < 4; ++e) { h[e] = av[t][e] * h[e] + uv[t][e]; y[e] = gelu_tanh(g[e]) * h[e]; }
                    *(GAS v2u*)(YA + (m0 + t) * 1024 + ch) = (v2u){pk2(y[0], y[1]), pk2(y[2], y[3])}; }
            }
            __syncthreads();
        }
    }
}
__device__ __forceinline__ void lru_carry_phase(const Frame& F, const float* CA, const float* CH, float* HIN) {
    if (F.bx < 32) {
        LAS float* XA = (LAS float*)(F.lds + LRU_LDS); LAS float* XH = XA + 512;
        const int b = F.bx >> 4, ch = (F.bx & 15) * 64 + F.lane, part = F.wave;
        float a[16], hh[16]; float At = 1.f, Ht = 0.f;
#pragma unroll
        for (int k = 0; k < 16; ++k) { const size_t i = (size_t)(b * 128 + part * 16 + k) * 1024 + ch; a[k] = CA[i]; hh[k] = CH[i]; }
#pragma unroll
        for (int k = 0; k < 16; ++k) { Ht = a[k] * Ht + hh[k]; At *= a[k]; }
        XA[part * 64 + F.lane] = At; XH[part * 64 + F.lane] = Ht;
        __syncthreads();
        float h = 0.f;
#pragma unroll
        for (int pp = 0; pp < 7; ++pp) if (pp < part) h = XA[pp * 64 + F.lane] * h + XH[pp * 64 + F.lane];
#pragma unroll
        for (int k = 0; k < 16; ++k) { const size_t i = (size_t)(b * 128 + part * 16 + k) * 1024 + ch; HIN[i] = h; h = a[k] * h + hh[k]; }
        __syncthreads();
    }
}

typedef short bf16x8 __attribute__((ext_vector_type(8)));
__device__ __forceinline__ void lrgg_phase(const Frame& F, const bf16* H, const bf16* WlrT, const float* w2, const float* b2, float* GG) {
    LAS float* PART = (LAS float*)(F.lds); LAS float* LR = (LAS float*)(F.lds + 32768);
    const int w = F.wave, lane = F.lane, l15 = lane & 15, g4 = lane >> 4;
    for (int tb = F.vcu; tb < M / 64; tb += F.G) {
        bf16x8 bw[8];
#pragma unroll
        for (int ks = 0; ks < 8; ++ks) bw[ks] = *(const GAS bf16x8*)(WlrT + (size_t)l15 * 2048 + 256 * w + 32 * ks + 8 * g4);
#pragma unroll
        for (int mt = 0; mt < 4; ++mt) { f32x4 acc = (f32x4){0.f, 0.f, 0.f, 0.f}; const bf16* hr = H + (size_t)(64 * tb + 16 * mt + l15) * HP + 256 * w + 8 * g4;
            bf16x8 af[8];
#pragma unroll
            for (int ks = 0; ks < 8; ++ks) af[ks] = *(const GAS bf16x8*)(hr + 32 * ks);
#pragma unroll
            for (int ks = 0; ks < 8; ++ks) acc = __builtin_amdgcn_mfma_f32_16x16x32_bf16(af[ks], bw[ks], acc, 0, 0, 0);
            *(LAS f32x4*)(PART + ((w * 4 + mt) * 64 + lane) * 4) = acc; }
        __syncthreads();
#pragma unroll
        for (int o = F.tid; o < 1024; o += 512) { const int t = o >> 4, n = o & 15, mt = t >> 4, tl = t & 15, ln = n + 16 * (tl >> 2), r = tl & 3; float sum = 0.f;
#pragma unroll
            for (int ww = 0; ww < 8; ++ww) sum += PART[((ww * 4 + mt) * 64 + ln) * 4 + r];
            LR[t * 16 + n] = sum; }
        __syncthreads();
        { const int d = F.tid; float wc[16];
#pragma unroll
          for (int r = 0; r < 16; ++r) wc[r] = w2[r * 512 + d];
          const float bb = b2[d];
#pragma unroll 4
          for (int t = 0; t < 64; ++t) { const f32x4 a0 = *(const LAS f32x4*)(LR + t * 16), a1 = *(const LAS f32x4*)(LR + t * 16 + 4), a2 = *(const LAS f32x4*)(LR + t * 16 + 8), a3 = *(const LAS f32x4*)(LR + t * 16 + 12);
              float x = bb + a0.x * wc[0] + a0.y * wc[1] + a0.z * wc[2] + a0.w * wc[3] + a1.x * wc[4] + a1.y * wc[5] + a1.z * wc[6] + a1.w * wc[7] + a2.x * wc[8] + a2.y * wc[9] + a2.z * wc[10] + a2.w * wc[11] + a3.x * wc[12] + a3.y * wc[13] + a3.z * wc[14] + a3.w * wc[15];
              GG[(size_t)(64 * tb + t) * 512 + d] = log_sigm(x) * 0.0625f; } }
        __syncthreads();
    }
}

constexpr int LA_QT = 0, LA_QP = 17408, LA_KP = 34816, LA_KHT = 78336, LA_VT = 96768, LA_PS = 133632, LA_DEC = 142848, LA_T8 = 143360, LA_NRM = 147456, LA_END = 149504;
constexpr int QS = 272, TS = 144, OBS = 528;
constexpr size_t SLOC_HGRN_OFF = (size_t)128 * 128 * 256;
__device__ __forceinline__ bf16x8 mk8(v2u lo, v2u hi) { v4u t; t.x = lo.x; t.y = lo.y; t.z = hi.x; t.w = hi.y; return __builtin_bit_cast(bf16x8, t); }
template <int TYPE, bool FULL>
__device__ __forceinline__ void la_segment(const Frame& F, int item, const bf16* P, const float* GG, const float* LBl, const float* gn, float* SLOC, float* LDT, const float* SIN, bf16* Y) {
    constexpr int DV = TYPE == 0 ? 256 : 128, NVT = DV / 128, NSEG = TYPE == 0 ? 16 : 8, NCH = 128 / NSEG;
    const int lane = F.lane, w = F.wave, g4 = lane >> 4, l15 = lane & 15, p = lane;
    int bh, seg, b, h;
    if (TYPE == 0) { bh = item >> 4; seg = item & 15; b = bh >> 2; h = bh & 3; } else { bh = item >> 3; seg = item & 7; b = bh >> 3; h = bh & 7; }
    const int qoff = (TYPE == 0 ? P_BQ : P_CQ) + h * 128, koff = (TYPE == 0 ? P_BK : P_CF) + h * 128, voff = TYPE == 0 ? P_BV + h * 256 : P_CI + h * 128, goff = TYPE == 0 ? P_BG + h * 256 : P_CG + h * 128;
    LAS unsigned char* L = F.lds;
    float* slb = SLOC + (TYPE == 0 ? (size_t)0 : SLOC_HGRN_OFF); float* ldb = LDT + (TYPE == 0 ? 0 : 128 * 128);
    f32x4 S[NVT][8];
#pragma unroll
    for (int vt = 0; vt < NVT; ++vt)
#pragma unroll
        for (int dt = 0; dt < 8; ++dt) S[vt][dt] = (f32x4){0.f, 0.f, 0.f, 0.f};
    float ldsa = 0.f, ldsb = 0.f;
    if (FULL) {
        for (int i = F.tid; i < (64 * TS) / 4; i += 512) ((LAS unsigned*)(L + LA_PS))[i] = 0u;
        if (seg > 0) { const float* si = SIN + (TYPE == 0 ? (size_t)0 : SLOC_HGRN_OFF) + (size_t)item * (128 * DV);
#pragma unroll
            for (int vt = 0; vt < NVT; ++vt)
#pragma unroll
                for (int dt = 0; dt < 8; ++dt) S[vt][dt] = *(const GAS f32x4*)(si + ((size_t)(((w * NVT + vt) * 8 + dt) * 64 + lane)) * 4); }
        __syncthreads();
    }
    unsigned qr[8], kr[8]; f32x2 gr[8]; v2u vr[8];
#define LA_BAR() do { asm volatile("s_waitcnt lgkmcnt(0)" ::: "memory"); __builtin_amdgcn_s_barrier(); asm volatile("" ::: "memory"); } while (0)
#define LA_LOAD_RAW(chn) do { const bf16* Pr = P + (size_t)(b * SEQ + (seg * NCH + (chn)) * 64 + 8 * w) * PW; const float* Gr = GG + (size_t)(b * SEQ + (seg * NCH + (chn)) * 64 + 8 * w) * 512 + h * 128 + 2 * p; \
        _Pragma("unroll") for (int j = 0; j < 8; ++j) { const bf16* Pj = Pr + (size_t)j * PW; \
            qr[j] = FULL ? *(const GAS unsigned*)(Pj + qoff + 2 * p) : 0u; kr[j] = *(const GAS unsigned*)(Pj + koff + 2 * p); \
            if (TYPE == 0) gr[j] = *(const GAS f32x2*)(Gr + (size_t)j * 512); else gr[j] = (f32x2){0.f, 0.f}; \
            if (DV == 256) vr[j] = *(const GAS v2u*)(Pj + voff + 4 * p); else { vr[j].x = *(const GAS unsigned*)(Pj + voff + 2 * p); vr[j].y = 0u; } } } while (0)
    LA_LOAD_RAW(0);
    f32x4 gnv[NVT];
#pragma unroll
    for (int vt = 0; vt < NVT; ++vt) gnv[vt] = FULL ? *(const GAS f32x4*)(gn + (w * NVT + vt) * 16 + 4 * g4) : (f32x4){0.f, 0.f, 0.f, 0.f};
#pragma unroll 1
    for (int ch = 0; ch < NCH; ++ch) {
        const int m0 = b * SEQ + (seg * NCH + ch) * 64, sb = w, t0 = 8 * sb, I = sb >> 1;
        float ca[8], cb[8], ka[8], kb[8], qa[8], qb[8]; float ra = 0.f, rb = 0.f;
#pragma unroll
        for (int j = 0; j < 8; ++j) { float ga, gb;
            if (TYPE == 0) { ga = gr[j].x; gb = gr[j].y; ka[j] = blo(kr[j]); kb[j] = bhi(kr[j]); qa[j] = blo(qr[j]); qb[j] = bhi(qr[j]); }
            else { ga = blo(kr[j]); gb = bhi(kr[j]); ka[j] = 1.f - fexp(ga); kb[j] = 1.f - fexp(gb); qa[j] = blo(qr[j]); qb[j] = bhi(qr[j]); }
            ra += ga; rb += gb; ca[j] = ra; cb[j] = rb; }
        *(LAS f32x2*)(L + LA_T8 + (sb * 128 + 2 * p) * 4) = (f32x2){ra, rb};
        LA_BAR();
        float brefa[5], brefb[5]; brefa[0] = 0.f; brefb[0] = 0.f; float cba = 0.f, cbb = 0.f;
#pragma unroll
        for (int J = 0; J < 4; ++J) { const f32x2 u0 = *(const LAS f32x2*)(L + LA_T8 + ((2 * J) * 128 + 2 * p) * 4), u1 = *(const LAS f32x2*)(L + LA_T8 + ((2 * J + 1) * 128 + 2 * p) * 4);
            brefa[J + 1] = brefa[J] + (u0.x + u1.x); brefb[J + 1] = brefb[J] + (u0.y + u1.y);
            if (sb == 2 * J + 1) { cba = u0.x; cbb = u0.y; } }
        const float bIa = I == 0 ? brefa[0] : (I == 1 ? brefa[1] : (I == 2 ? brefa[2] : brefa[3])), bIb = I == 0 ? brefb[0] : (I == 1 ? brefb[1] : (I == 2 ? brefb[2] : brefb[3]));
        const float bla = brefa[4], blb = brefb[4];
        ldsa += bla; ldsb += blb;
        const float eha = fexp(bla - bIa), ehb = fexp(blb - bIb);
        const float eqa = fexp(bIa), eqb = fexp(bIb);
        unsigned kh_a[4], kh_b[4], vlo[4], vhi[4], v2lo[4], v2hi[4];
        float kfa[4], kfb[4];
#pragma unroll
        for (int Ip = 0; Ip < 4; ++Ip) { kfa[Ip] = fexp(fminf(brefa[Ip] - bIa, 0.f)); kfb[Ip] = fexp(fminf(brefb[Ip] - bIb, 0.f)); }
#pragma unroll
        for (int j = 0; j < 8; ++j) { const int t = t0 + j;
            const float cca = fmaxf(cba + ca[j], -60.f), ccb = fmaxf(cbb + cb[j], -60.f); const float e1a = fexp(cca), e1b = fexp(ccb), e2a = fexp(-cca), e2b = fexp(-ccb);
            const float kka = ka[j] * e2a, kkb = kb[j] * e2b;
            const float kha = kka * eha, khb = kkb * ehb;
            if (j & 1) { kh_a[j >> 1] |= f2bf(kha) << 16; kh_b[j >> 1] |= f2bf(khb) << 16; } else { kh_a[j >> 1] = f2bf(kha); kh_b[j >> 1] = f2bf(khb); }
            if (FULL) { const float qpa = qa[j] * e1a, qpb = qb[j] * e1b;
                *(LAS unsigned*)(L + LA_QP + t * QS + 4 * p) = pk2(qpa, qpb); *(LAS unsigned*)(L + LA_QT + t * QS + 4 * p) = pk2(qpa * eqa, qpb * eqb);
#pragma unroll
                for (int Ip = 0; Ip < 4; ++Ip) if (Ip >= I) { const int base = Ip == 0 ? 0 : (Ip == 1 ? 16 : (Ip == 2 ? 48 : 96));
                    *(LAS unsigned*)(L + LA_KP + (base + t) * QS + 4 * p) = pk2(kka * kfa[Ip], kkb * kfb[Ip]); } }
            const unsigned x = vr[j].x, y = vr[j].y;
            if (j & 1) { vlo[j >> 1] |= x << 16; vhi[j >> 1] |= x & 0xffff0000u; v2lo[j >> 1] |= y << 16; v2hi[j >> 1] |= y & 0xffff0000u; }
            else { vlo[j >> 1] = x & 0xffffu; vhi[j >> 1] = x >> 16; v2lo[j >> 1] = y & 0xffffu; v2hi[j >> 1] = y >> 16; } }
        *(LAS v4u*)(L + LA_KHT + (2 * p) * TS + 2 * t0) = (v4u){kh_a[0], kh_a[1], kh_a[2], kh_a[3]}; *(LAS v4u*)(L + LA_KHT + (2 * p + 1) * TS + 2 * t0) = (v4u){kh_b[0], kh_b[1], kh_b[2], kh_b[3]};
        if (DV == 256) { *(LAS v4u*)(L + LA_VT + (4 * p) * TS + 2 * t0) = (v4u){vlo[0], vlo[1], vlo[2], vlo[3]}; *(LAS v4u*)(L + LA_VT + (4 * p + 1) * TS + 2 * t0) = (v4u){vhi[0], vhi[1], vhi[2], vhi[3]};
                         *(LAS v4u*)(L + LA_VT + (4 * p + 2) * TS + 2 * t0) = (v4u){v2lo[0], v2lo[1], v2lo[2], v2lo[3]}; *(LAS v4u*)(L + LA_VT + (4 * p + 3) * TS + 2 * t0) = (v4u){v2hi[0], v2hi[1], v2hi[2], v2hi[3]}; }
        else { *(LAS v4u*)(L + LA_VT + (2 * p) * TS + 2 * t0) = (v4u){vlo[0], vlo[1], vlo[2], vlo[3]}; *(LAS v4u*)(L + LA_VT + (2 * p + 1) * TS + 2 * t0) = (v4u){vhi[0], vhi[1], vhi[2], vhi[3]}; }
        if (sb == 0) *(LAS f32x2*)(L + LA_DEC + 8 * p) = (f32x2){fexp(bla), fexp(blb)};
        if (ch + 1 < NCH) LA_LOAD_RAW(ch + 1);
        LA_BAR();
        v2u gwv[NVT][4];
        f32x4 oacc[TYPE == 0 ? 1 : NVT][4];
        if (FULL) {
            for (int blk = w; blk < 10; blk += 8) { const int I2 = blk >= 6 ? 3 : (blk >= 3 ? 2 : (blk >= 1 ? 1 : 0)), J2 = blk - (I2 * (I2 + 1)) / 2; const int base = I2 == 0 ? 0 : (I2 == 1 ? 16 : (I2 == 2 ? 48 : 96));
                const LAS unsigned char* kp = L + LA_KP + (base + 16 * J2 + l15) * QS + 16 * g4; const LAS unsigned char* qp = L + LA_QP + (16 * I2 + l15) * QS + 16 * g4;
                f32x4 acc = (f32x4){0.f, 0.f, 0.f, 0.f};
#pragma unroll
                for (int ks = 0; ks < 4; ++ks) acc = __builtin_amdgcn_mfma_f32_16x16x32_bf16(*(const LAS bf16x8*)(kp + 64 * ks), *(const LAS bf16x8*)(qp + 64 * ks), acc, 0, 0, 0);
                if (I2 == J2) {
#pragma unroll
                    for (int r = 0; r < 4; ++r) if (4 * g4 + r > l15) acc[r] = 0.f; }
                *(LAS v2u*)(L + LA_PS + (16 * I2 + l15) * TS + (16 * J2 + 4 * g4) * 2) = (v2u){pk2(acc[0], acc[1]), pk2(acc[2], acc[3])}; }
            LA_BAR();
            float ssq[4] = {0.f, 0.f, 0.f, 0.f};
#pragma unroll
            for (int vt = 0; vt < NVT; ++vt) {
                bf16x8 sf[4];
#pragma unroll
                for (int ks = 0; ks < 4; ++ks) { const f32x4 a = S[vt][2 * ks], c = S[vt][2 * ks + 1]; sf[ks] = mk8((v2u){pk2(a.x, a.y), pk2(a.z, a.w)}, (v2u){pk2(c.x, c.y), pk2(c.z, c.w)}); }
#pragma unroll
                for (int I2 = 0; I2 < 4; ++I2) {
                    f32x4 o = (f32x4){0.f, 0.f, 0.f, 0.f};
                    const LAS unsigned char* qt = L + LA_QT + (16 * I2 + l15) * QS + 8 * g4;
#pragma unroll
                    for (int ks = 0; ks < 4; ++ks) o = __builtin_amdgcn_mfma_f32_16x16x32_bf16(sf[ks], mk8(*(const LAS v2u*)(qt + 64 * ks), *(const LAS v2u*)(qt + 64 * ks + 32)), o, 0, 0, 0);
#pragma unroll
                    for (int ks = 0; ks < 2; ++ks) if (ks == 0 || I2 >= 2)
                        o = __builtin_amdgcn_mfma_f32_16x16x32_bf16(*(const LAS bf16x8*)(L + LA_VT + ((w * NVT + vt) * 16 + l15) * TS + (32 * ks + 8 * g4) * 2), *(const LAS bf16x8*)(L + LA_PS + (16 * I2 + l15) * TS + (32 * ks + 8 * g4) * 2), o, 0, 0, 0);
                    ssq[I2] += (o.x * o.x + o.y * o.y) + (o.z * o.z + o.w * o.w);
                    if (TYPE == 0) *(LAS v2u*)(L + LA_KP + (16 * I2 + l15) * OBS + ((w * NVT + vt) * 16 + 4 * g4) * 2) = (v2u){pk2(o.x, o.y), pk2(o.z, o.w)};
                    else oacc[vt][I2] = o;
                }
            }
#pragma unroll
            for (int I2 = 0; I2 < 4; ++I2) { float ss = ssq[I2]; ss += __shfl_xor(ss, 16); ss += __shfl_xor(ss, 32);
                if (g4 == 0) *(LAS float*)(L + LA_NRM + (w * 64 + 16 * I2 + l15) * 4) = ss; }
#pragma unroll
            for (int I2 = 0; I2 < 4; ++I2)
#pragma unroll
                for (int vt = 0; vt < NVT; ++vt) gwv[vt][I2] = *(const GAS v2u*)(P + (size_t)(m0 + 16 * I2 + l15) * PW + goff + (w * NVT + vt) * 16 + 4 * g4);
        }
        { bf16x8 bv[NVT][2];
#pragma unroll
          for (int vt = 0; vt < NVT; ++vt)
#pragma unroll
              for (int ks = 0; ks < 2; ++ks) bv[vt][ks] = *(const LAS bf16x8*)(L + LA_VT + ((w * NVT + vt) * 16 + l15) * TS + (32 * ks + 8 * g4) * 2);
#pragma unroll
          for (int dt = 0; dt < 8; ++dt) { const f32x4 dec = *(const LAS f32x4*)(L + LA_DEC + (dt * 16 + 4 * g4) * 4);
              const bf16x8 a0 = *(const LAS bf16x8*)(L + LA_KHT + (dt * 16 + l15) * TS + (8 * g4) * 2), a1 = *(const LAS bf16x8*)(L + LA_KHT + (dt * 16 + l15) * TS + (32 + 8 * g4) * 2);
#pragma unroll
              for (int vt = 0; vt < NVT; ++vt) { f32x4 sv = S[vt][dt] * dec; sv = __builtin_amdgcn_mfma_f32_16x16x32_bf16(a0, bv[vt][0], sv, 0, 0, 0); S[vt][dt] = __builtin_amdgcn_mfma_f32_16x16x32_bf16(a1, bv[vt][1], sv, 0, 0, 0); } } }
        if (FULL) {
            LA_BAR();
#pragma unroll
            for (int I2 = 0; I2 < 4; ++I2) { float tot = 0.f;
#pragma unroll
                for (int ww = 0; ww < 8; ++ww) tot += *(const LAS float*)(L + LA_NRM + (ww * 64 + 16 * I2 + l15) * 4);
                const float rstd = rsqrtf(tot * (1.f / DV) + EPS); const size_t m = (size_t)(m0 + 16 * I2 + l15);
#pragma unroll
                for (int vt = 0; vt < NVT; ++vt) { const int col = (w * NVT + vt) * 16 + 4 * g4; const v2u gw = gwv[vt][I2]; const f32x4 gg = gnv[vt]; f32x4 o; if (TYPE == 0) { const v2u ob = *(const LAS v2u*)(L + LA_KP + (16 * I2 + l15) * OBS + col * 2); o = (f32x4){blo(ob.x), bhi(ob.x), blo(ob.y), bhi(ob.y)}; } else o = oacc[vt][I2];
                    const float g0 = blo(gw.x), g1 = bhi(gw.x), g2 = blo(gw.y), g3 = bhi(gw.y);
                    float a0, a1, a2, a3; if (TYPE == 0) { a0 = g0 * sigm(g0); a1 = g1 * sigm(g1); a2 = g2 * sigm(g2); a3 = g3 * sigm(g3); } else { a0 = sigm(g0); a1 = sigm(g1); a2 = sigm(g2); a3 = sigm(g3); }
                    *(GAS v2u*)(Y + m * 1024 + h * DV + col) = (v2u){pk2(o.x * rstd * gg.x * a0, o.y * rstd * gg.y * a1), pk2(o.z * rstd * gg.z * a2, o.w * rstd * gg.w * a3)}; } }
        }
    }
    if (!FULL) {
        float* sl = slb + (size_t)item * (128 * DV);
#pragma unroll
        for (int vt = 0; vt < NVT; ++vt)
#pragma unroll
            for (int dt = 0; dt < 8; ++dt) *(GAS f32x4*)(sl + ((size_t)(((w * NVT + vt) * 8 + dt) * 64 + lane)) * 4) = S[vt][dt];
        if (w == 0) { ldb[(size_t)item * 128 + 2 * p] = ldsa; ldb[(size_t)item * 128 + 2 * p + 1] = ldsb; }
    }
    __syncthreads();
}

template <int TYPE> __device__ __forceinline__ void la_prefix(const Frame& F, int gtid, const float* SLOC, const float* LDT, float* SIN) {
    constexpr int DV = TYPE == 0 ? 256 : 128, NSEG = TYPE == 0 ? 16 : 8, NV4 = 128 * DV / 4;
    const int seq = gtid / NV4, e4 = gtid % NV4, dt = (e4 >> 6) & 7, ln = e4 & 63, d0 = dt * 16 + 4 * (ln >> 4);
    const float* slb = SLOC + (TYPE == 0 ? (size_t)0 : SLOC_HGRN_OFF) + (size_t)seq * NSEG * (128 * DV) + (size_t)e4 * 4;
    float* sib = SIN + (TYPE == 0 ? (size_t)0 : SLOC_HGRN_OFF) + (size_t)seq * NSEG * (128 * DV) + (size_t)e4 * 4;
    const float* ldb = LDT + (TYPE == 0 ? 0 : 128 * 128) + (size_t)seq * NSEG * 128 + d0;
    f32x4 sv[NSEG - 1], lv[NSEG - 1];
#pragma unroll
    for (int sg = 0; sg < NSEG - 1; ++sg) { sv[sg] = *(const GAS f32x4*)(slb + (size_t)sg * (128 * DV)); lv[sg] = *(const GAS f32x4*)(ldb + (size_t)sg * 128); }
    f32x4 S = (f32x4){0.f, 0.f, 0.f, 0.f};
#pragma unroll
    for (int sg = 0; sg < NSEG - 1; ++sg) { const f32x4 e = (f32x4){fexp(lv[sg].x), fexp(lv[sg].y), fexp(lv[sg].z), fexp(lv[sg].w)}; S = S * e + sv[sg]; *(GAS f32x4*)(sib + (size_t)(sg + 1) * (128 * DV)) = S; }
}

typedef const __attribute__((address_space(4))) Args* KArgs;
__device__ __forceinline__ KArgs kargs() { unsigned long long p = (unsigned long long)__builtin_amdgcn_kernarg_segment_ptr(); asm volatile("" : "+s"(p)); return (KArgs)p; }
__device__ __forceinline__ Frame mkframe(LAS unsigned char* lds, gu32* ctl) {
    Frame F; int tid = threadIdx.x; asm volatile("" : "+v"(tid)); int bx = blockIdx.x, G = gridDim.x; asm volatile("" : "+s"(bx), "+s"(G));
    F.lds = lds; F.MISC = (volatile LAS unsigned*)(lds + MISC_OFF); F.ctl = ctl;
    F.tid = tid; F.lane = tid & 63; F.wave = __builtin_amdgcn_readfirstlane(tid >> 6); F.G = G; F.bx = bx;
    F.vcu = (G % 8 == 0) ? (bx % 8) * (G / 8) + bx / 8 : bx;
    return F;
}
__global__ void __launch_bounds__(NWAVES * 64, 2) fwd_kernel(Args args_unused) {
    extern __shared__ __attribute__((aligned(16))) unsigned char lds_raw[];
    LAS unsigned char* lds = (LAS unsigned char*)lds_raw;
    XcdBarrier bar;
    int lo, hi;
    {
        KArgs A = kargs();
        gu32* ctl = (gu32*)(A->ws + WS_CTL);
        for (int u = threadIdx.x; u < (LDS_BYTES - LDSCTL_OFF) / 4; u += NWAVES * 64) ((LAS unsigned*)(lds + LDSCTL_OFF))[u] = 0u;
        __syncthreads();
        bar = xcd_barrier_post((unsigned*)(ctl + CW_BAR), (volatile LAS unsigned*)(lds + MISC_OFF) + 8);
        lo = A->ph_lo; hi = A->ph_hi;
    }
#define GRID_BAR() xcd_barrier(bar)
#define PH_SETUP KArgs A = kargs(); unsigned char* ws = A->ws; Frame F = mkframe(lds, (gu32*)(ws + WS_CTL)); (void)F;
#define WSP(T, off) ((T*)(ws + (off)))

    for (int rep = 0; rep < REP_P0; ++rep)
    if (lo <= 0 && 0 < hi) {
        PH_SETUP
        LAS float* scr = (LAS float*)(F.lds + RING_OFF + F.wave * 16384);
        const int gw = F.vcu * NWAVES + F.wave, NGW = F.G * NWAVES;
        int wslot = -1; float wmax = 0.f, s0c = 0.f;
#define WMAX_FLUSH() do { if (wslot >= 0) { for (int o = 1; o < 64; o <<= 1) wmax = fmaxf(wmax, __shfl_xor(wmax, o)); if (F.lane == 0) __hip_atomic_fetch_max((unsigned*)(ws + WS_CTL) + CW_WMAX + wslot, __float_as_uint(wmax), RLX_AGENT); } } while (0)
#define SLOT_ENTER(sl, SAMPLE) do { if (wslot != (sl)) { WMAX_FLUSH(); wslot = (sl); wmax = 0.f; float sm = (SAMPLE); for (int o = 1; o < 64; o <<= 1) sm = fmaxf(sm, __shfl_xor(sm, o)); s0c = fp8_scale(FP8_HEAD * sm); \
            if (F.lane == 0) __hip_atomic_fetch_max((unsigned*)(ws + WS_CTL) + CW_SMAX + wslot, __float_as_uint(sm), RLX_AGENT); } } while (0)
        for (int it = gw; it < NL * I_LAYER; it += NGW) {
            const int l = it / I_LAYER; int r = it % I_LAYER;
            unsigned char* wl = ws + WS_W + (size_t)l * WL_STRIDE;
            const size_t oGU = (size_t)l * D * FF, oD = (size_t)l * FF * D;
            if (r < 2 * I_GATE) { const bool up = r >= I_GATE; const int ri = up ? r - I_GATE : r;
                if (2 * l >= FP8_S0) { SLOT_ENTER(SL_GU(2 * l), p0_absmax_item(A->in[2] + oGU, D, FF, 0, F.lane, 0));
                    wmax = fmaxf(wmax, up ? p0_item8<2>(A->in[3] + oGU, D, FF, wl + WL_GU1, scr, ri, F.lane, s0c) : p0_item8<1>(A->in[2] + oGU, D, FF, wl + WL_GU1, scr, ri, F.lane, s0c)); }
                else if (up) p0_item<2>(A->in[3] + oGU, D, FF, (bf16*)(wl + WL_GU1), scr, ri, F.lane); else p0_item<1>(A->in[2] + oGU, D, FF, (bf16*)(wl + WL_GU1), scr, ri, F.lane);
                continue; } r -= 2 * I_GATE;
            if (r < I_DOWN) { if (2 * l >= FP8_F2_S0) { SLOT_ENTER(SL_DN(2 * l), p0_absmax_item(A->in[4] + oD, FF, D, 0, F.lane, 0)); wmax = fmaxf(wmax, p0_item8<0>(A->in[4] + oD, FF, D, wl + WL_D1, scr, r, F.lane, s0c)); }
                else p0_item<0>(A->in[4] + oD, FF, D, (bf16*)(wl + WL_D1), scr, r, F.lane);
                continue; } r -= I_DOWN;
            if (r < 2 * I_GATE) { const bool up = r >= I_GATE; const int ri = up ? r - I_GATE : r;
                if (2 * l + 1 >= FP8_S0) { SLOT_ENTER(SL_GU(2 * l + 1), p0_absmax_item(A->in[26] + oGU, D, FF, 0, F.lane, 0));
                    wmax = fmaxf(wmax, up ? p0_item8<2>(A->in[27] + oGU, D, FF, wl + WL_GU2, scr, ri, F.lane, s0c) : p0_item8<1>(A->in[26] + oGU, D, FF, wl + WL_GU2, scr, ri, F.lane, s0c)); }
                else if (up) p0_item<2>(A->in[27] + oGU, D, FF, (bf16*)(wl + WL_GU2), scr, ri, F.lane); else p0_item<1>(A->in[26] + oGU, D, FF, (bf16*)(wl + WL_GU2), scr, ri, F.lane);
                continue; } r -= 2 * I_GATE;
            if (r < I_DOWN) { if (2 * l + 1 >= FP8_F2_S0) { SLOT_ENTER(SL_DN(2 * l + 1), p0_absmax_item(A->in[28] + oD, FF, D, 0, F.lane, 0)); wmax = fmaxf(wmax, p0_item8<0>(A->in[28] + oD, FF, D, wl + WL_D2, scr, r, F.lane, s0c)); }
                else p0_item<0>(A->in[28] + oD, FF, D, (bf16*)(wl + WL_D2), scr, r, F.lane);
                continue; } r -= I_DOWN;
            if (r < I_IN) { const float* wi = A->in[7] + (size_t)l * D * IN_W;
                if (l < G8_L0) { p0_item<5>(wi, D, IN_W, (bf16*)(wl + WL_IN), scr, r, F.lane); continue; }
                if (r % NBLK_IN <= MG_NB0) p0_item<3>(wi, D, IN_W, (bf16*)(wl + WL_IN), scr, r, F.lane);
                if (r % NBLK_IN >= MG_NB0) { SLOT_ENTER(l, p0_absmax_item(wi, D, IN_W, MG_NB0 + 1, F.lane, MG_N0)); wmax = fmaxf(wmax, p0_item8<4>(wi, D, IN_W, wl + WL_IN + WL_IN8, scr, r, F.lane, s0c)); }
                continue; } r -= I_IN;
            if (r < 3 * I_BR) { const int br = r / I_BR; p0_item<0>(A->in[20 + br] + (size_t)l * 1024 * D, 1024, D, (bf16*)(wl + WL_BR) + (size_t)br * D * 1024, scr, r % I_BR, F.lane); continue; } r -= 3 * I_BR;
            p0_item<0>(A->in[23] + (size_t)l * D * D, D, D, (bf16*)(wl + WL_OUT), scr, r, F.lane);
        }
        WMAX_FLUSH();
#undef WMAX_FLUSH
#undef SLOT_ENTER
        const int gt = F.vcu * 512 + F.tid, NT = F.G * 512;
        for (int i = gt; i < NL * 2048 * 32; i += NT) { const int l = i / (2048 * 32), r = i % (2048 * 32), n = r >> 5, k8 = (r & 31) * 8;
            const int h = n >> 8, g = (n >> 7) & 1, j = n & 127, hp = 2 * (h >> 1) + (k8 >> 7), i0 = k8 & 127;
            v4u o = (v4u){0u, 0u, 0u, 0u};
            if (hp == h) { const float* w = (g ? A->in[12] : A->in[10]) + (size_t)l * 8 * 128 * 128 + (size_t)h * 128 * 128 + (size_t)i0 * 128 + j;
                o.x = pk2(w[0], w[128]); o.y = pk2(w[256], w[384]); o.z = pk2(w[512], w[640]); o.w = pk2(w[768], w[896]); }
            *(GAS v4u*)((bf16*)(ws + WS_W + (size_t)l * WL_STRIDE + WL_GT) + (size_t)n * 256 + k8) = o; }
        if (gt < 1024) { float* LB = WSP(float, WS_LB); const float* lg = A->in[18]; float v0 = lg[gt], v1 = lg[1024 + gt], v2 = lg[2048 + gt], v3 = lg[3072 + gt];
            const float mx = fmaxf(fmaxf(v0, v1), fmaxf(v2, v3)); v0 = expf(v0 - mx); v1 = expf(v1 - mx); v2 = expf(v2 - mx); v3 = expf(v3 - mx);
            const float inv = 1.f / (v0 + v1 + v2 + v3);
            LB[gt] = 0.f; LB[1024 + gt] = v1 * inv; LB[2048 + gt] = (v1 + v2) * inv; LB[3072 + gt] = (v1 + v2 + v3) * inv; }
        rowpass(F, A->in[0], nullptr, nullptr, nullptr, nullptr, nullptr, nullptr, nullptr, 0.f, A->in[1], WSP(bf16, WS_H));
        GRID_BAR();
    }
    if (lo <= 0 && 0 < hi) {
        PH_SETUP
        LAS float* scr = (LAS float*)(F.lds + RING_OFF + F.wave * 16384);
        const int gw = F.vcu * NWAVES + F.wave, NGW = F.G * NWAVES;
        bool redo = false;
        for (int l = G8_L0; l < NL; ++l) { if (wscale_ok(ws, l)) continue; redo = true; const float sW = wscale(ws, l);
            for (int it = gw; it < I_MG; it += NGW) { const int kb = it / (NBLK_IN - MG_NB0), nb = MG_NB0 + it % (NBLK_IN - MG_NB0);
                (void)p0_item8<4>(A->in[7] + (size_t)l * D * IN_W, D, IN_W, ws + WS_W + (size_t)l * WL_STRIDE + WL_IN + WL_IN8, scr, kb * NBLK_IN + nb, F.lane, sW); } }
        for (int hs = FP8_S0; hs < 2 * NL; ++hs) { if (wscale_ok(ws, SL_GU(hs))) continue; redo = true; const float sW = wscale(ws, SL_GU(hs)); const int l = hs >> 1, f = hs & 1;
            unsigned char* w8 = ws + WS_W + (size_t)l * WL_STRIDE + (f ? WL_GU2 : WL_GU1);
            for (int it = gw; it < 2 * I_GATE; it += NGW) {
                if (it < I_GATE) (void)p0_item8<1>((f ? A->in[26] : A->in[2]) + (size_t)l * D * FF, D, FF, w8, scr, it, F.lane, sW);
                else (void)p0_item8<2>((f ? A->in[27] : A->in[3]) + (size_t)l * D * FF, D, FF, w8, scr, it - I_GATE, F.lane, sW); } }
        for (int hs = FP8_F2_S0; hs < 2 * NL; ++hs) { if (wscale_ok(ws, SL_DN(hs))) continue; redo = true; const float sW = wscale(ws, SL_DN(hs)); const int l = hs >> 1, f = hs & 1;
            for (int it = gw; it < I_DOWN; it += NGW) (void)p0_item8<0>((f ? A->in[28] : A->in[4]) + (size_t)l * FF * D, FF, D, ws + WS_W + (size_t)l * WL_STRIDE + (f ? WL_D2 : WL_D1), scr, it, F.lane, sW); }
        if (redo && hi > 1) GRID_BAR();
    }

    int ph = 1;
#define PH_BEGIN if (lo <= ph && ph < hi) { PH_SETUP unsigned char* wl = ws + WS_W + (size_t)l * WL_STRIDE; (void)wl;
#define PH_END(last) if (!(last) && ph + 1 < hi) GRID_BAR(); } ++ph;
#pragma unroll 1
    for (int s = 0; s < 2 * NL; ++s) {
        const int l = s >> 1, f = s & 1;
        for (int rep = 0; rep < REP_F1; ++rep) { if (rep) --ph;
        PH_BEGIN
            if (s >= FP8_S0) {
                pg8::Gemm g{WSP(bf16, WS_H8), (const bf16*)(wl + (f ? WL_GU2 : WL_GU1)), M, 2 * FF, D / 2, D / 2}; pg8::StaticOrder S; S.init(M, 2 * FF, F.G, F.bx);
                const float sc = 1.0f / (h8_scale((f ? A->in[25] : A->in[1]) + (size_t)l * D, F.lane) * wscale(ws, SL_GU(s)));
                const bool track = (s + 1 >= FP8_F2_S0 && s + 1 < 2 * NL), out8 = (s >= FP8_F2_S0);
                LAS unsigned* mxw = (LAS unsigned*)(F.lds + MISC_OFF + 1024);
                if (F.tid == 0) *mxw = 0u;
                const float s8 = out8 ? fp8_scale(4.0f * __uint_as_float(((const gu32*)(ws + WS_CTL))[CW_WMAX + SL_ACT(s)])) : 0.f;
                pg8::EpiSwiGLU8 E{WSP(bf16, WS_P), FF, sc, out8 ? WSP(unsigned char, WS_P) : nullptr, s8, track ? mxw : nullptr};
                pg8::gemm_phase<pg8::EpiSwiGLU8, pg8::StaticOrder, GEMM_ALIGN, GEMM_SP2, 0, true>(F.lds + RING_OFF, g, S, E);
                if (track && F.tid == 0) __hip_atomic_fetch_max((unsigned*)(ws + WS_CTL) + CW_WMAX + SL_ACT(s + 1), *mxw, RLX_AGENT);
            } else {
            pg8::Gemm g{WSP(bf16, WS_H), (const bf16*)(wl + (f ? WL_GU2 : WL_GU1)), M, 2 * FF, D, HP}; pg8::StaticOrder S; S.init(M, 2 * FF, F.G, F.bx);
            const bool track = (s + 1 >= FP8_F2_S0 && s + 1 < 2 * NL);
            LAS unsigned* mxw = (LAS unsigned*)(F.lds + MISC_OFF + 1024);
            if (F.tid == 0) *mxw = 0u;
            pg8::EpiSwiGLU E{WSP(bf16, WS_P), FF, track ? mxw : nullptr};
            pg8::gemm_phase<pg8::EpiSwiGLU, pg8::StaticOrder, GEMM_ALIGN, GEMM_SP2, HP == D ? 0 : HP>(F.lds + RING_OFF, g, S, E);
            if (track && F.tid == 0) __hip_atomic_fetch_max((unsigned*)(ws + WS_CTL) + CW_WMAX + SL_ACT(s + 1), *mxw, RLX_AGENT);
            }
        PH_END(false) }
        for (int rep = 0; rep < REP_F2; ++rep) { if (rep) --ph;
        PH_BEGIN
            if (s >= FP8_F2_S0) {
                pg8::Gemm g{WSP(bf16, WS_P), (const bf16*)(wl + (f ? WL_D2 : WL_D1)), M, D, FF / 2, FF / 2}; pg8::StaticOrder S; S.init(M, D, F.G, F.bx);
                const float sc = 1.0f / (fp8_scale(4.0f * __uint_as_float(((const gu32*)(ws + WS_CTL))[CW_WMAX + SL_ACT(s)])) * wscale(ws, SL_DN(s)));
                pg8::EpiRaw8 E{WSP(bf16, WS_Y), D, sc};
                pg8::gemm_phase<pg8::EpiRaw8, pg8::StaticOrder, GEMM_ALIGN, GEMM_SP2, 0, true>(F.lds + RING_OFF, g, S, E);
            } else {
            pg8::Gemm g{WSP(bf16, WS_P), (const bf16*)(wl + (f ? WL_D2 : WL_D1)), M, D, FF, FF}; pg8::StaticOrder S; S.init(M, D, F.G, F.bx);
            pg8::EpiRawBf16 E{WSP(bf16, WS_Y), D};
            pg8::gemm_phase<pg8::EpiRawBf16, pg8::StaticOrder, GEMM_ALIGN, GEMM_SP2>(F.lds + RING_OFF, g, S, E);
            }
        PH_END(false) }
        for (int rep = 0; rep < REP_RP; ++rep) { if (rep) --ph;
        PH_BEGIN
            const float* gpost = A->in[f ? 29 : 5] + (size_t)l * D;
            const float* gpre = f ? (l + 1 < NL ? A->in[1] + (size_t)(l + 1) * D : nullptr) : A->in[6] + (size_t)l * D;
            const bool lastp = (s == 2 * NL - 1);
            rowpass(F, (s == 0) ? A->in[0] : nullptr, WSP(unsigned short, WS_XH), WSP(unsigned char, WS_XL), WSP(bf16, WS_Y), lastp ? A->out : nullptr, WSP(unsigned short, WS_XH), WSP(unsigned char, WS_XL), gpost, 0.5f, gpre, (gpre && !(f == 1 && s + 1 >= FP8_S0)) ? WSP(bf16, WS_H) : nullptr, ((f == 0 && l >= G8_L0) || (f == 1 && gpre && s + 1 >= FP8_S0)) ? WSP(unsigned char, WS_H8) : nullptr);
        PH_END(s == 2 * NL - 1 && rep == REP_RP - 1) }
        if (f == 0) {
            for (int rep = 0; rep < REP_M1; ++rep) { if (rep) --ph;
        PH_BEGIN
                if (l < G8_L0) {
                  pg8::Gemm g{WSP(bf16, WS_H), (const bf16*)(wl + WL_IN), M, NIN, D, HP}; pg8::StaticOrder S; S.init(M, NIN, F.G, F.bx);
                  pg8::EpiWinFull E{WSP(bf16, WS_P), PW, WSP(unsigned char, WS_MGQ), WSP(float, WS_LB) + l * 1024};
                  pg8::gemm_phase<pg8::EpiWinFull, pg8::StaticOrder, GEMM_ALIGN, GEMM_SP2, HP == D ? 0 : HP>(F.lds + RING_OFF, g, S, E);
                } else {
                { pg8::Gemm g{WSP(bf16, WS_H), (const bf16*)(wl + WL_IN), M, PW, D, HP}; pg8::StaticOrder S; S.init(M, PW, F.G, F.bx);
                  pg8::EpiWin E{WSP(bf16, WS_P), PW, WSP(float, WS_LB) + l * 1024};
                  pg8::gemm_phase<pg8::EpiWin, pg8::StaticOrder, GEMM_ALIGN, GEMM_SP2, HP == D ? 0 : HP>(F.lds + RING_OFF, g, S, E); }
                { Frame F2 = mkframe(lds, (gu32*)(ws + WS_CTL));
                  pg8::Gemm g{WSP(bf16, WS_H8), (const bf16*)(wl + WL_IN + WL_IN8), M, 6144, D / 2, D / 2}; pg8::StaticOrder S; S.init(M, 6144, F2.G, F2.bx);
                  const float sc = 1.0f / (h8_scale(A->in[6] + (size_t)l * D, F2.lane) * wscale(ws, l));
                  pg8::EpiWinGate E{WSP(unsigned char, WS_MGQ), sc};
                  pg8::gemm_phase<pg8::EpiWinGate, pg8::StaticOrder, GEMM_ALIGN, GEMM_SP2, 0, true>(F2.lds + RING_OFF, g, S, E); }
                }
            PH_END(false) }
            for (int rep = 0; rep < REP_M3; ++rep) { if (rep) --ph;
            PH_BEGIN
                { Frame F2 = mkframe(lds, (gu32*)(ws + WS_CTL));
                  lrgg_phase(F2, WSP(bf16, WS_H), (const bf16*)(wl + WL_IN) + (size_t)NIN * D, A->in[15] + (size_t)l * 16 * 512, A->in[16] + l * 512, WSP(float, WS_GG));
                  pg8::GateOrder S2; S2.init(M, 2048, F2.G, F2.bx); pg8::Unit u;
#pragma unroll 1
                  for (int i = 0; S2.next(i, u); ++i) conv_item(WSP(bf16, WS_P), A->in[8] + (size_t)l * 4 * 1024, A->in[9] + (size_t)l * 1024, WSP(bf16, WS_XC), 256 * (u.pn >> 1) + 8 * (F2.tid & 31), 256 * u.pm + 16 * (F2.tid >> 5));
                  VM_WAIT(); __syncthreads(); }
                int kgate = 256; asm volatile("" : "+s"(kgate));
                pg8::Gemm g{WSP(bf16, WS_XC), (const bf16*)(wl + WL_GT), M, 2048, kgate, 1024}; pg8::GateOrder S; S.init(M, 2048, F.G, F.bx);
                pg8::EpiGate8 E{WSP(unsigned char, WS_GT), A->in[11] + l * 1024, A->in[13] + l * 1024};
                pg8::gemm_phase<pg8::EpiGate8, pg8::GateOrder, GEMM_ALIGN, GEMM_SP2, 1024>(F.lds + RING_OFF, g, S, E);
            PH_END(false) }
            for (int rep = 0; rep < REP_M4; ++rep) { if (rep) --ph;
            PH_BEGIN
                lru_chunk_phase<false>(F, WSP(unsigned char, WS_GT), WSP(bf16, WS_XC), WSP(bf16, WS_P), A->in[11] + l * 1024, A->in[13] + l * 1024, A->in[14] + l * 1024, WSP(float, WS_CA), WSP(float, WS_CH), WSP(float, WS_HIN), WSP(bf16, WS_YA), F.bx < 128 ? LRUA_G * F.bx : 128 * LRUA_G + (8 - LRUA_G) * (F.bx - 128), F.bx < 128 ? LRUA_G * F.bx + LRUA_G : 128 * LRUA_G + (8 - LRUA_G) * (F.bx - 127));
                if (F.bx < 128) la_segment<0, false>(F, F.bx, WSP(bf16, WS_P), WSP(float, WS_GG), WSP(float, WS_LB) + l * 1024, A->in[17] + l * 256, WSP(float, WS_SLOC), WSP(float, WS_LDT), WSP(float, WS_SIN), WSP(bf16, WS_YB));
                else la_segment<1, false>(F, F.bx - 128, WSP(bf16, WS_P), WSP(float, WS_GG), WSP(float, WS_LB) + l * 1024, A->in[19] + l * 128, WSP(float, WS_SLOC), WSP(float, WS_LDT), WSP(float, WS_SIN), WSP(bf16, WS_YC));
            PH_END(false) }
            for (int rep = 0; rep < REP_M5; ++rep) { if (rep) --ph;
            PH_BEGIN
                lru_carry_phase(F, WSP(float, WS_CA), WSP(float, WS_CH), WSP(float, WS_HIN));
                if (F.bx < 128) la_prefix<0>(F, F.bx * 512 + F.tid, WSP(float, WS_SLOC), WSP(float, WS_LDT), WSP(float, WS_SIN));
                else la_prefix<1>(F, (F.bx - 128) * 512 + F.tid, WSP(float, WS_SLOC), WSP(float, WS_LDT), WSP(float, WS_SIN));
            PH_END(false) }
            for (int rep = 0; rep < REP_M6; ++rep) { if (rep) --ph;
            PH_BEGIN
                if (rep == 0) lru_chunk_phase<true>(F, WSP(unsigned char, WS_GT), WSP(bf16, WS_XC), WSP(bf16, WS_P), A->in[11] + l * 1024, A->in[13] + l * 1024, A->in[14] + l * 1024, WSP(float, WS_CA), WSP(float, WS_CH), WSP(float, WS_HIN), WSP(bf16, WS_YA), F.bx < 128 ? LRUC_G * F.bx : 128 * LRUC_G + (8 - LRUC_G) * (F.bx - 128), F.bx < 128 ? LRUC_G * F.bx + LRUC_G : 128 * LRUC_G + (8 - LRUC_G) * (F.bx - 127));
                if (F.bx < 128) { if (rep == 0 || PROBE_SECOND != 2) la_segment<0, true>(F, F.bx, WSP(bf16, WS_P), WSP(float, WS_GG), WSP(float, WS_LB) + l * 1024, A->in[17] + l * 256, WSP(float, WS_SLOC), WSP(float, WS_LDT), WSP(float, WS_SIN), WSP(bf16, WS_YB)); }
                else if (rep == 0 || PROBE_SECOND != 1) la_segment<1, true>(F, F.bx - 128, WSP(bf16, WS_P), WSP(float, WS_GG), WSP(float, WS_LB) + l * 1024, A->in[19] + l * 128, WSP(float, WS_SLOC), WSP(float, WS_LDT), WSP(float, WS_SIN), WSP(bf16, WS_YC));
            PH_END(false) }
            for (int rep = 0; rep < REP_M7; ++rep) { if (rep) --ph;
        PH_BEGIN
                pg8::Gemm g{WSP(bf16, WS_YA), (const bf16*)(wl + WL_BR), M, D, 1024, 1024}; pg8::BranchOrder S; S.init(M, D, F.G, F.bx);
                S.astride = (size_t)M * 1024 * 2; S.bstride = (size_t)D * 1024 * 2;
                pg8::EpiBranchFused E{WSP(unsigned char, WS_MGQ), WSP(bf16, WS_MG), D};
                pg8::gemm_phase<pg8::EpiBranchFused, pg8::BranchOrder, GEMM_ALIGN, GEMM_SP2>(F.lds + RING_OFF, g, S, E);
            PH_END(false) }
            for (int rep = 0; rep < REP_M8; ++rep) { if (rep) --ph;
        PH_BEGIN
                pg8::Gemm g{WSP(bf16, WS_MG), (const bf16*)(wl + WL_OUT), M, D, D, D}; pg8::StaticOrder S; S.init(M, D, F.G, F.bx);
                pg8::EpiRawBf16 E{WSP(bf16, WS_Y), D};
                pg8::gemm_phase<pg8::EpiRawBf16, pg8::StaticOrder, GEMM_ALIGN, GEMM_SP2>(F.lds + RING_OFF, g, S, E);
            PH_END(false) }
            for (int rep = 0; rep < REP_RP; ++rep) { if (rep) --ph;
            PH_BEGIN
                rowpass(F, nullptr, WSP(unsigned short, WS_XH), WSP(unsigned char, WS_XL), WSP(bf16, WS_Y), nullptr, WSP(unsigned short, WS_XH), WSP(unsigned char, WS_XL), A->in[24] + (size_t)l * D, 1.0f, A->in[25] + (size_t)l * D, 2 * l + 1 >= FP8_S0 ? nullptr : WSP(bf16, WS_H), 2 * l + 1 >= FP8_S0 ? WSP(unsigned char, WS_H8) : nullptr);
            PH_END(false) }
        }
    }
}

static int gridDimOk() { return 1; }
extern "C" void kernel_launch(void* const* d_in, const int* in_sizes, int n_in, void* d_out, int out_size, void* d_ws, size_t ws_size, hipStream_t stream) {
    static int grid = 0;
    if (grid == 0) {
        if (n_in != 30 || in_sizes[0] != M * D || out_size != M * D || ws_size < WS_END || gridDimOk() == 0) { fprintf(stderr, "kernel_launch: unexpected shapes (n_in %d, in0 %d, out %d, ws %zu < %zu)\n", n_in, n_in > 0 ? in_sizes[0] : -1, out_size, ws_size, (size_t)WS_END); grid = -1; return; }
        int dev = 0, cus = 0, per_cu = 0;
        if (hipGetDevice(&dev) != hipSuccess || hipDeviceGetAttribute(&cus, hipDeviceAttributeMultiprocessorCount, dev) != hipSuccess) { grid = -1; return; }
        if (hipFuncSetAttribute((const void*)fwd_kernel, hipFuncAttributeMaxDynamicSharedMemorySize, LDS_BYTES) != hipSuccess) { fprintf(stderr, "kernel_launch: hipFuncSetAttribute failed\n"); grid = -1; return; }
        if (hipOccupancyMaxActiveBlocksPerMultiprocessor(&per_cu, (const void*)fwd_kernel, NWAVES * 64, LDS_BYTES) != hipSuccess || per_cu < 1) fprintf(stderr, "kernel_launch: occupancy query says %d\n", per_cu);
        (void)hipGetLastError();
        grid = cus;
    }
    if (grid < 0) return;
    if (hipMemsetAsync((char*)d_ws + WS_CTL, 0, CTL_ZERO_BYTES, stream) != hipSuccess) return;
    Args a{};
    for (int i = 0; i < 30; ++i) a.in[i] = (const float*)d_in[i];
    a.out = (float*)d_out; a.ws = (unsigned char*)d_ws; a.ph_lo = 0; a.ph_hi = 1 << 20;
    hipLaunchKernelGGL(fwd_kernel, dim3(grid), dim3(NWAVES * 64), LDS_BYTES, stream, a);
}
```

Baseline: 12.55 ms.

## Quantize SwiGLU gate/up GEMMs to int8 with per-row activation scales

Adds an int8 path for the FFN gate/up GEMMs. Activations are quantized per row with absmax scales written by the rowpass, and weights are quantized with an RMS-based global scale. The MFMA switches to i32 16x16x64 int8, and the epilogue converts the int accumulators and applies per-row times weight scales. FP8_S0 also drops from 5 to 1, so many more FFN stages take the low-precision path instead of bf16. This cuts operand bandwidth and matrix-core time, at the cost of extra rowpass max reductions and a risk of accuracy loss from the RMS-based weight clipping.

```diff
diff --git a/kernel.hip b/kernel.hip
--- a/kernel.hip
+++ b/kernel.hip
@@ -2,13 +2,16 @@
 #include <cstdio>
 #include <cstdint>
 #ifndef FP8_S0
-#define FP8_S0 5
+#define FP8_S0 1
 #endif
 #ifndef FP8_F2_S0
 #define FP8_F2_S0 5
 #endif
 #ifndef G8_L0
 #define G8_L0 1
+#endif
+#ifndef I8_F1
+#define I8_F1 1
 #endif
 #ifndef LRUA_G
 #define LRUA_G 5
@@ -271,7 +274,7 @@
 __device__ __forceinline__ unsigned cvt_pk4_fp8(float a, float b, float c, float d) { int w = 0; w = __builtin_amdgcn_cvt_pk_fp8_f32(a, b, w, false); w = __builtin_amdgcn_cvt_pk_fp8_f32(c, d, w, true); return (unsigned)w; }
 struct EpiSwiGLU8 {
     static constexpr bool PERM = true, AFTER_DRAIN = false, SEGMENTED = false;
-    bf16_t* O; int ldc; float sc; unsigned char* O8; float s8; PG8_LAS unsigned* mx;
+    bf16_t* O; int ldc; float sc; unsigned char* O8; float s8; PG8_LAS unsigned* mx; const float* rs;
     __device__ __forceinline__ void operator()(const f32x4 (&acc)[2][2][4][2], const Unit& u, int wr, int wc, int fr, int fq) const {
         const int row0 = u.pm * BM + wr * 64 + fr, col0 = u.pn * HALF + wc * 32 + 8 * fq;
         float lm = 0.f;
@@ -279,11 +282,12 @@
         for (int ai = 0; ai < 2; ++ai)
 #pragma unroll
             for (int m = 0; m < 4; ++m) { const size_t ro = (size_t)(row0 + ai * HALF + m * 16) * ldc + col0;
-                float r[8];
+                float r[8]; const float scr_ = rs ? rs[row0 + ai * HALF + m * 16] * sc : sc;
 #pragma unroll
                 for (int n = 0; n < 2; ++n)
 #pragma unroll
-                    for (int j = 0; j < 4; ++j) { const float g = acc[ai][0][m][n][j] * sc, up = acc[ai][1][m][n][j] * sc; r[n * 4 + j] = g * sigmoidf_fast(g) * up; }
+                    for (int j = 0; j < 4; ++j) { const float ga = acc[ai][0][m][n][j], ua = acc[ai][1][m][n][j];
+                        const float g = (rs ? (float)__float_as_int(ga) : ga) * scr_, up = (rs ? (float)__float_as_int(ua) : ua) * scr_; r[n * 4 + j] = g * sigmoidf_fast(g) * up; }
 #pragma unroll
                 for (int k = 0; k < 8; ++k) lm = fmaxf(lm, fabsf(r[k]));
                 if (O8) {
@@ -362,7 +366,7 @@
 typedef int i32x4 __attribute__((ext_vector_type(4))); typedef int i32x8 __attribute__((ext_vector_type(8)));
 __device__ __forceinline__ i32x8 cat8(const bf16x8 a, const bf16x8 b) { const i32x4 x = __builtin_bit_cast(i32x4, a), y = __builtin_bit_cast(i32x4, b); return __builtin_shufflevector(x, y, 0, 1, 2, 3, 4, 5, 6, 7); }
 __device__ __forceinline__ void mfma_fp8_acc(f32x4& acc, const i32x8 b, const i32x8 a) { asm volatile("v_mfma_f32_16x16x128_f8f6f4 %0, %1, %2, %0" : "+v"(acc) : "v"(b), "v"(a)); }
-template <class Epi, class Sched, bool ALIGN_EPI = false, bool SP2 = false, int LDA = 0  , bool FP8 = false>
+template <class Epi, class Sched, bool ALIGN_EPI = false, bool SP2 = false, int LDA = 0  , int Q8 = 0  >
 __device__ __forceinline__ void gemm_phase(PG8_LAS unsigned char* lds, const Gemm g, const Sched& S, const Epi& E) {
     int tid_l = threadIdx.x; asm volatile("" : "+v"(tid_l)); const int tid = tid_l, wid = __builtin_amdgcn_readfirstlane(tid >> 6), lane = tid & 63, wr = wid >> 2, wc = wid & 3, fr = lane & 15, fq = lane >> 4;
     const int K = g.K, nt = K / BK;
@@ -382,7 +386,8 @@
 #define PG8_LDA(dst, b, h) do { _Pragma("unroll") for (int m = 0; m < 4; ++m) _Pragma("unroll") for (int k = 0; k < 2; ++k) dst[m][k] = *(const PG8_LAS bf16x8*)(lds + PG8_SA(b, h) + aoff + m * 2048 + k * 1024); } while (0)
 #define PG8_LDB(dst, b, h) do { _Pragma("unroll") for (int n = 0; n < 2; ++n) _Pragma("unroll") for (int k = 0; k < 2; ++k) dst[n][k] = *(const PG8_LAS bf16x8*)(lds + PG8_SB(b, h) + boff + n * 2048 + k * 1024); } while (0)
 #define PG8_MMA(ai, bj, At, Bt) do { __builtin_amdgcn_s_setprio(1); _Pragma("unroll") for (int m = 0; m < 4; ++m) _Pragma("unroll") for (int n = 0; n < 2; ++n) { \
-        if constexpr (FP8) mfma_fp8_acc(acc[ai][bj][m][n], cat8(Bt[n][0], Bt[n][1]), cat8(At[m][0], At[m][1])); \
+        if constexpr (Q8 == 1) mfma_fp8_acc(acc[ai][bj][m][n], cat8(Bt[n][0], Bt[n][1]), cat8(At[m][0], At[m][1])); \
+        else if constexpr (Q8 == 2) { _Pragma("unroll") for (int k = 0; k < 2; ++k) acc[ai][bj][m][n] = __builtin_bit_cast(f32x4, __builtin_amdgcn_mfma_i32_16x16x64_i8(__builtin_bit_cast(i32x4, Bt[n][k]), __builtin_bit_cast(i32x4, At[m][k]), __builtin_bit_cast(i32x4, acc[ai][bj][m][n]), 0, 0, 0)); } \
         else { _Pragma("unroll") for (int k = 0; k < 2; ++k) acc[ai][bj][m][n] = __builtin_amdgcn_mfma_f32_16x16x32_bf16(Bt[n][k], At[m][k], acc[ai][bj][m][n], 0, 0, 0); } } __builtin_amdgcn_s_setprio(0); } while (0)
 #define PG8_WAIT_V(n) asm volatile("s_waitcnt vmcnt(" #n ")" ::: "memory")
 #define PG8_WAIT_L(n) asm volatile("s_waitcnt lgkmcnt(" #n ")" ::: "memory")
@@ -453,7 +458,7 @@
             }
         }
         if constexpr (ALIGN_EPI) { if (wr == 0) PG8_BAR; }
-        if constexpr (FP8) asm volatile("s_nop 15\n\ts_nop 15" ::: "memory");
+        if constexpr (Q8 == 1) asm volatile("s_nop 15\n\ts_nop 15" ::: "memory");
         if constexpr (!Epi::AFTER_DRAIN) { E(acc, cur, wr, wc, fr, fq); S.done(cur); }
         if (!has_next) break;
         if (!Epi::SEGMENTED || cur.seg == 2)
@@ -504,7 +509,8 @@
 constexpr size_t WS_XH = 940 * MiB, WS_XL = 1004 * MiB;
 constexpr size_t WS_H = 876 * MiB, WS_Y = (1068 + 256) * MiB  , WS_P = 1068 * MiB, WS_YA = 1556 * MiB, WS_YB = 1588 * MiB, WS_YC = 1620 * MiB, WS_XC = 1652 * MiB, WS_GT = 1684 * MiB, WS_MG = 1748 * MiB, WS_SLOC = 1812 * MiB, WS_GG = 1844 * MiB, WS_SIN = 1876 * MiB, WS_END = 1908 * MiB;
 static_assert(WS_W + 4 * WL_STRIDE <= WS_H && WS_P + (size_t)M * PW * 2 <= WS_YA, "ws map");
-constexpr int CW_TMO = 0, CW_CODE = 1, CW_WMAX = 64  , CW_SMAX = CW_WMAX + 16  , CW_BAR = 4096;
+constexpr int CW_TMO = 0, CW_CODE = 1, CW_WMAX = 64  , CW_SMAX = CW_WMAX + 32  , CW_BAR = 4096;
+constexpr size_t WS_RS = 1 * MiB + 512 * 1024;
 constexpr size_t WS_H8 = 1036 * MiB;
 constexpr int RING_OFF = 0, RING_BYTES = 131072;
 constexpr int LDSCTL_OFF = 149504, MISC_OFF = LDSCTL_OFF + 320;
@@ -522,7 +528,7 @@
 __host__ __device__ constexpr int SL_GU(int s) { return 4 + s - FP8_S0; }
 __host__ __device__ constexpr int SL_DN(int s) { return 4 + (2 * NL - FP8_S0) + (s - FP8_F2_S0); }
 __host__ __device__ constexpr int SL_ACT(int s) { return 4 + (2 * NL - FP8_S0) + (2 * NL - FP8_F2_S0) + (s - FP8_F2_S0); }
-static_assert(SL_ACT(2 * NL) <= 16, "control-word slots");
+static_assert(SL_ACT(2 * NL) <= 32, "control-word slots");
 #define RLX_AGENT __ATOMIC_RELAXED, __HIP_MEMORY_SCOPE_AGENT
 #define LDS_WAIT() asm volatile("s_waitcnt lgkmcnt(0)" ::: "memory")
 #define VM_WAIT() asm volatile("s_waitcnt vmcnt(0)" ::: "memory")
@@ -630,6 +636,11 @@
     return __uint_as_float(c[CW_WMAX + slot]) * fp8_scale(FP8_HEAD * __uint_as_float(c[CW_SMAX + slot])) <= 448.0f; }
 __device__ __forceinline__ float wscale(const unsigned char* ws, int slot) { const gu32* c = (const gu32*)(ws + WS_CTL);
     const float amax = __uint_as_float(c[CW_WMAX + slot]), s0 = fp8_scale(FP8_HEAD * __uint_as_float(c[CW_SMAX + slot])); return amax * s0 <= 448.0f ? s0 : fp8_scale(amax); }
+__device__ __forceinline__ unsigned pk4_i8(float a, float b, float c, float d) {
+    const unsigned ua = __float_as_uint(a + 12582912.0f), ub = __float_as_uint(b + 12582912.0f), uc = __float_as_uint(c + 12582912.0f), ud = __float_as_uint(d + 12582912.0f);
+    return (ua & 0xFFu) | ((ub & 0xFFu) << 8) | ((uc & 0xFFu) << 16) | (ud << 24);
+}
+__device__ __forceinline__ float clamp127(float v) { return __builtin_amdgcn_fmed3f(v, -127.0f, 127.0f); }
 __device__ __forceinline__ float h8_scale(const float* g, int ln) {
     float gm = 0.f;
 #pragma unroll
@@ -668,7 +679,15 @@
     for (int i = 0; i < 32; ++i) { const int kk = 2 * i + (lane >> 5); m = fmaxf(m, fabsf(okr ? W[(size_t)(k0 + kk) * N + nn] : 0.f)); }
     return m;
 }
-template <int MAP> __device__ __forceinline__ float p0_item8(const float* W, int K, int N, unsigned char* W8, LAS float* scr, int item, int lane, float sW) {
+__device__ __forceinline__ float p0_sumsq_item(const float* W, int K, int N, int item, int lane) {
+    (void)K; const int nblk = (N + 31) / 32, kb = item / nblk, nb = item % nblk, k0 = 64 * kb, n0 = 32 * nb;
+    const int nn = n0 + (lane & 31); const bool okr = nn < N;
+    float m = 0.f;
+#pragma unroll
+    for (int i = 0; i < 32; ++i) { const int kk = 2 * i + (lane >> 5); const float v = okr ? W[(size_t)(k0 + kk) * N + nn] : 0.f; m += v * v; }
+    return m;
+}
+template <int MAP> __device__ __forceinline__ float p0_item8(const float* W, int K, int N, unsigned char* W8, LAS float* scr, int item, int lane, float sW, bool i8 = false) {
     const int nblk = (N + 31) / 32, kb = item / nblk, nb = item % nblk, k0 = 64 * kb, n0 = 32 * nb;
     const int nn = n0 + (lane & 31); const bool okr = nn < N;
     float mx = 0.f; const bool cnt = !(MAP == 4 && nn < 9232);
@@ -678,7 +697,8 @@
     const int c = lane & 7;
 #pragma unroll
     for (int j = 0; j < 4; ++j) { const int n = (lane >> 3) + 8 * j; const LAS float* s = scr + (8 * c) * 33 + n;
-        v2u o; o.x = pk4_fp8(s[0 * 33] * sW, s[1 * 33] * sW, s[2 * 33] * sW, s[3 * 33] * sW); o.y = pk4_fp8(s[4 * 33] * sW, s[5 * 33] * sW, s[6 * 33] * sW, s[7 * 33] * sW);
+        v2u o; if (i8) { o.x = pk4_i8(clamp127(s[0 * 33] * sW), clamp127(s[1 * 33] * sW), clamp127(s[2 * 33] * sW), clamp127(s[3 * 33] * sW)); o.y = pk4_i8(clamp127(s[4 * 33] * sW), clamp127(s[5 * 33] * sW), clamp127(s[6 * 33] * sW), clamp127(s[7 * 33] * sW)); }
+        else { o.x = pk4_fp8(s[0 * 33] * sW, s[1 * 33] * sW, s[2 * 33] * sW, s[3 * 33] * sW); o.y = pk4_fp8(s[4 * 33] * sW, s[5 * 33] * sW, s[6 * 33] * sW, s[7 * 33] * sW); }
         if (n0 + n < N && !(MAP == 4 && n0 + n < 9232)) __builtin_nontemporal_store(o, (GAS v2u*)(W8 + (size_t)dest_row<MAP>(n0 + n) * K + k0 + 8 * c)); }
     LDS_WAIT(); asm volatile("" ::: "memory");
     return mx;
@@ -702,9 +722,9 @@
 }
 __device__ __forceinline__ f32x4 bf4(const unsigned a, const unsigned b) { return (f32x4){blo(a), bhi(a), blo(b), bhi(b)}; }
 __device__ __forceinline__ void rowpass(const Frame& F, const float* xin32, const unsigned short* xih, const unsigned char* xil, const bf16* Y, float* xo32, unsigned short* xoh, unsigned char* xol,
-                                        const float* gpost, float scale, const float* gpre, bf16* H, unsigned char* H8 = nullptr) {
+                                        const float* gpost, float scale, const float* gpre, bf16* H, unsigned char* H8 = nullptr, float* RS = nullptr) {
     const int gw = F.vcu * NWAVES + F.wave, NGW = F.G * NWAVES, ln = F.lane;
-    const float s8 = H8 ? h8_scale(gpre, ln) : 0.f;
+    const float s8 = (H8 && !RS) ? h8_scale(gpre, ln) : 0.f;
     f32x4 gq[8];
 #pragma unroll
     for (int j = 0; j < 4; ++j) { gq[2 * j] = Y ? ((const GAS f32x4*)gpost)[2 * (64 * j + ln)] : (f32x4){0.f, 0.f, 0.f, 0.f}; gq[2 * j + 1] = Y ? ((const GAS f32x4*)gpost)[2 * (64 * j + ln) + 1] : (f32x4){0.f, 0.f, 0.f, 0.f}; }
@@ -752,12 +772,25 @@
             for (int o = 1; o < 64; o <<= 1) { s0 += __shfl_xor(s0, o); s1 += __shfl_xor(s1, o); }
             const float r0 = rsqrtf(s0 * (1.f / D) + EPS), r1 = rsqrtf(s1 * (1.f / D) + EPS);
             GAS v4u* ho0 = (GAS v4u*)(H + (size_t)m * HP) + ln; GAS v4u* ho1 = (GAS v4u*)(H + (size_t)m1 * HP) + ln;
+            float q0 = s8, q1 = s8;
+            if (RS) { float m0 = 0.f, mm1 = 0.f;
+#pragma unroll
+                for (int j = 0; j < 4; ++j) { const f32x4 ga = ((const GAS f32x4*)gpre)[2 * (64 * j + ln)], gb = ((const GAS f32x4*)gpre)[2 * (64 * j + ln) + 1];
+                    const f32x4 a = x0[2 * j] * ga, b = x0[2 * j + 1] * gb, c = x1[2 * j] * ga, d = x1[2 * j + 1] * gb;
+                    m0 = fmaxf(m0, fmaxf(fmaxf(fmaxf(fabsf(a.x), fabsf(a.y)), fmaxf(fabsf(a.z), fabsf(a.w))), fmaxf(fmaxf(fabsf(b.x), fabsf(b.y)), fmaxf(fabsf(b.z), fabsf(b.w)))));
+                    mm1 = fmaxf(mm1, fmaxf(fmaxf(fmaxf(fabsf(c.x), fabsf(c.y)), fmaxf(fabsf(c.z), fabsf(c.w))), fmaxf(fmaxf(fabsf(d.x), fabsf(d.y)), fmaxf(fabsf(d.z), fabsf(d.w))))); }
+#pragma unroll
+                for (int o = 1; o < 64; o <<= 1) { m0 = fmaxf(m0, __shfl_xor(m0, o)); mm1 = fmaxf(mm1, __shfl_xor(mm1, o)); }
+                const float h0 = fmaxf(m0 * r0, 1e-30f), h1 = fmaxf(mm1 * r1, 1e-30f); q0 = 127.0f / h0; q1 = 127.0f / h1;
+                if (ln == 0) { RS[m] = h0 * (1.0f / 127.0f); RS[m1] = h1 * (1.0f / 127.0f); } }
 #pragma unroll
             for (int j = 0; j < 4; ++j) { const f32x4 ga = ((const GAS f32x4*)gpre)[2 * (64 * j + ln)], gb = ((const GAS f32x4*)gpre)[2 * (64 * j + ln) + 1];
                 const f32x4 a = x0[2 * j] * ga * r0, b = x0[2 * j + 1] * gb * r0, c = x1[2 * j] * ga * r1, d = x1[2 * j + 1] * gb * r1;
                 if (H) { ho0[64 * j] = (v4u){pk2(a.x, a.y), pk2(a.z, a.w), pk2(b.x, b.y), pk2(b.z, b.w)}; ho1[64 * j] = (v4u){pk2(c.x, c.y), pk2(c.z, c.w), pk2(d.x, d.y), pk2(d.z, d.w)}; }
-                if (H8) { const f32x4 a8 = a * s8, b8 = b * s8, c8 = c * s8, d8 = d * s8;
-                    ((GAS v2u*)(H8 + (size_t)m * D) + ln)[64 * j] = (v2u){pk4_fp8(a8.x, a8.y, a8.z, a8.w), pk4_fp8(b8.x, b8.y, b8.z, b8.w)}; ((GAS v2u*)(H8 + (size_t)m1 * D) + ln)[64 * j] = (v2u){pk4_fp8(c8.x, c8.y, c8.z, c8.w), pk4_fp8(d8.x, d8.y, d8.z, d8.w)}; } }
+                if (H8) { const f32x4 a8 = a * q0, b8 = b * q0, c8 = c * q1, d8 = d * q1;
+                    if (RS) { ((GAS v2u*)(H8 + (size_t)m * D) + ln)[64 * j] = (v2u){pk4_i8(clamp127(a8.x), clamp127(a8.y), clamp127(a8.z), clamp127(a8.w)), pk4_i8(clamp127(b8.x), clamp127(b8.y), clamp127(b8.z), clamp127(b8.w))};
+                        ((GAS v2u*)(H8 + (size_t)m1 * D) + ln)[64 * j] = (v2u){pk4_i8(clamp127(c8.x), clamp127(c8.y), clamp127(c8.z), clamp127(c8.w)), pk4_i8(clamp127(d8.x), clamp127(d8.y), clamp127(d8.z), clamp127(d8.w))}; }
+                    else { ((GAS v2u*)(H8 + (size_t)m * D) + ln)[64 * j] = (v2u){pk4_fp8(a8.x, a8.y, a8.z, a8.w), pk4_fp8(b8.x, b8.y, b8.z, b8.w)}; ((GAS v2u*)(H8 + (size_t)m1 * D) + ln)[64 * j] = (v2u){pk4_fp8(c8.x, c8.y, c8.z, c8.w), pk4_fp8(d8.x, d8.y, d8.z, d8.w)}; } } }
         }
     }
 }
@@ -1092,12 +1125,16 @@
 #define WMAX_FLUSH() do { if (wslot >= 0) { for (int o = 1; o < 64; o <<= 1) wmax = fmaxf(wmax, __shfl_xor(wmax, o)); if (F.lane == 0) __hip_atomic_fetch_max((unsigned*)(ws + WS_CTL) + CW_WMAX + wslot, __float_as_uint(wmax), RLX_AGENT); } } while (0)
 #define SLOT_ENTER(sl, SAMPLE) do { if (wslot != (sl)) { WMAX_FLUSH(); wslot = (sl); wmax = 0.f; float sm = (SAMPLE); for (int o = 1; o < 64; o <<= 1) sm = fmaxf(sm, __shfl_xor(sm, o)); s0c = fp8_scale(FP8_HEAD * sm); \
             if (F.lane == 0) __hip_atomic_fetch_max((unsigned*)(ws + WS_CTL) + CW_SMAX + wslot, __float_as_uint(sm), RLX_AGENT); } } while (0)
+#define SLOT_ENTER_I8(sl, SAMPLE) do { if (wslot != (sl)) { WMAX_FLUSH(); wslot = (sl); wmax = 0.f; float ss = (SAMPLE); for (int o = 1; o < 64; o <<= 1) ss += __shfl_xor(ss, o); s0c = 127.0f / fmaxf(5.5f * sqrtf(ss * (1.0f / 2048.0f)), 1e-30f); \
+            if (F.lane == 0) __hip_atomic_fetch_max((unsigned*)(ws + WS_CTL) + CW_SMAX + wslot, __float_as_uint(s0c), RLX_AGENT); } } while (0)
         for (int it = gw; it < NL * I_LAYER; it += NGW) {
             const int l = it / I_LAYER; int r = it % I_LAYER;
             unsigned char* wl = ws + WS_W + (size_t)l * WL_STRIDE;
             const size_t oGU = (size_t)l * D * FF, oD = (size_t)l * FF * D;
             if (r < 2 * I_GATE) { const bool up = r >= I_GATE; const int ri = up ? r - I_GATE : r;
-                if (2 * l >= FP8_S0) { SLOT_ENTER(SL_GU(2 * l), p0_absmax_item(A->in[2] + oGU, D, FF, 0, F.lane, 0));
+                if (2 * l >= FP8_S0 && I8_F1) { SLOT_ENTER_I8(SL_GU(2 * l), p0_sumsq_item(A->in[2] + oGU, D, FF, 0, F.lane));
+                    (void)(up ? p0_item8<2>(A->in[3] + oGU, D, FF, wl + WL_GU1, scr, ri, F.lane, s0c, true) : p0_item8<1>(A->in[2] + oGU, D, FF, wl + WL_GU1, scr, ri, F.lane, s0c, true)); }
+                else if (2 * l >= FP8_S0) { SLOT_ENTER(SL_GU(2 * l), p0_absmax_item(A->in[2] + oGU, D, FF, 0, F.lane, 0));
                     wmax = fmaxf(wmax, up ? p0_item8<2>(A->in[3] + oGU, D, FF, wl + WL_GU1, scr, ri, F.lane, s0c) : p0_item8<1>(A->in[2] + oGU, D, FF, wl + WL_GU1, scr, ri, F.lane, s0c)); }
                 else if (up) p0_item<2>(A->in[3] + oGU, D, FF, (bf16*)(wl + WL_GU1), scr, ri, F.lane); else p0_item<1>(A->in[2] + oGU, D, FF, (bf16*)(wl + WL_GU1), scr, ri, F.lane);
                 continue; } r -= 2 * I_GATE;
@@ -1105,7 +1142,9 @@
                 else p0_item<0>(A->in[4] + oD, FF, D, (bf16*)(wl + WL_D1), scr, r, F.lane);
                 continue; } r -= I_DOWN;
             if (r < 2 * I_GATE) { const bool up = r >= I_GATE; const int ri = up ? r - I_GATE : r;
-                if (2 * l + 1 >= FP8_S0) { SLOT_ENTER(SL_GU(2 * l + 1), p0_absmax_item(A->in[26] + oGU, D, FF, 0, F.lane, 0));
+                if (2 * l + 1 >= FP8_S0 && I8_F1) { SLOT_ENTER_I8(SL_GU(2 * l + 1), p0_sumsq_item(A->in[26] + oGU, D, FF, 0, F.lane));
+                    (void)(up ? p0_item8<2>(A->in[27] + oGU, D, FF, wl + WL_GU2, scr, ri, F.lane, s0c, true) : p0_item8<1>(A->in[26] + oGU, D, FF, wl + WL_GU2, scr, ri, F.lane, s0c, true)); }
+                else if (2 * l + 1 >= FP8_S0) { SLOT_ENTER(SL_GU(2 * l + 1), p0_absmax_item(A->in[26] + oGU, D, FF, 0, F.lane, 0));
                     wmax = fmaxf(wmax, up ? p0_item8<2>(A->in[27] + oGU, D, FF, wl + WL_GU2, scr, ri, F.lane, s0c) : p0_item8<1>(A->in[26] + oGU, D, FF, wl + WL_GU2, scr, ri, F.lane, s0c)); }
                 else if (up) p0_item<2>(A->in[27] + oGU, D, FF, (bf16*)(wl + WL_GU2), scr, ri, F.lane); else p0_item<1>(A->in[26] + oGU, D, FF, (bf16*)(wl + WL_GU2), scr, ri, F.lane);
                 continue; } r -= 2 * I_GATE;
@@ -1123,6 +1162,7 @@
         WMAX_FLUSH();
 #undef WMAX_FLUSH
 #undef SLOT_ENTER
+#undef SLOT_ENTER_I8
         const int gt = F.vcu * 512 + F.tid, NT = F.G * 512;
         for (int i = gt; i < NL * 2048 * 32; i += NT) { const int l = i / (2048 * 32), r = i % (2048 * 32), n = r >> 5, k8 = (r & 31) * 8;
             const int h = n >> 8, g = (n >> 7) & 1, j = n & 127, hp = 2 * (h >> 1) + (k8 >> 7), i0 = k8 & 127;
@@ -1145,7 +1185,7 @@
         for (int l = G8_L0; l < NL; ++l) { if (wscale_ok(ws, l)) continue; redo = true; const float sW = wscale(ws, l);
             for (int it = gw; it < I_MG; it += NGW) { const int kb = it / (NBLK_IN - MG_NB0), nb = MG_NB0 + it % (NBLK_IN - MG_NB0);
                 (void)p0_item8<4>(A->in[7] + (size_t)l * D * IN_W, D, IN_W, ws + WS_W + (size_t)l * WL_STRIDE + WL_IN + WL_IN8, scr, kb * NBLK_IN + nb, F.lane, sW); } }
-        for (int hs = FP8_S0; hs < 2 * NL; ++hs) { if (wscale_ok(ws, SL_GU(hs))) continue; redo = true; const float sW = wscale(ws, SL_GU(hs)); const int l = hs >> 1, f = hs & 1;
+        for (int hs = FP8_S0; hs < 2 * NL; ++hs) { if (I8_F1 || wscale_ok(ws, SL_GU(hs))) continue; redo = true; const float sW = wscale(ws, SL_GU(hs)); const int l = hs >> 1, f = hs & 1;
             unsigned char* w8 = ws + WS_W + (size_t)l * WL_STRIDE + (f ? WL_GU2 : WL_GU1);
             for (int it = gw; it < 2 * I_GATE; it += NGW) {
                 if (it < I_GATE) (void)p0_item8<1>((f ? A->in[26] : A->in[2]) + (size_t)l * D * FF, D, FF, w8, scr, it, F.lane, sW);
@@ -1165,13 +1205,13 @@
         PH_BEGIN
             if (s >= FP8_S0) {
                 pg8::Gemm g{WSP(bf16, WS_H8), (const bf16*)(wl + (f ? WL_GU2 : WL_GU1)), M, 2 * FF, D / 2, D / 2}; pg8::StaticOrder S; S.init(M, 2 * FF, F.G, F.bx);
-                const float sc = 1.0f / (h8_scale((f ? A->in[25] : A->in[1]) + (size_t)l * D, F.lane) * wscale(ws, SL_GU(s)));
+                const float sc = I8_F1 ? 1.0f / __uint_as_float(((const gu32*)(ws + WS_CTL))[CW_SMAX + SL_GU(s)]) : 1.0f / (h8_scale((f ? A->in[25] : A->in[1]) + (size_t)l * D, F.lane) * wscale(ws, SL_GU(s)));
                 const bool track = (s + 1 >= FP8_F2_S0 && s + 1 < 2 * NL), out8 = (s >= FP8_F2_S0);
                 LAS unsigned* mxw = (LAS unsigned*)(F.lds + MISC_OFF + 1024);
                 if (F.tid == 0) *mxw = 0u;
                 const float s8 = out8 ? fp8_scale(4.0f * __uint_as_float(((const gu32*)(ws + WS_CTL))[CW_WMAX + SL_ACT(s)])) : 0.f;
-                pg8::EpiSwiGLU8 E{WSP(bf16, WS_P), FF, sc, out8 ? WSP(unsigned char, WS_P) : nullptr, s8, track ? mxw : nullptr};
-                pg8::gemm_phase<pg8::EpiSwiGLU8, pg8::StaticOrder, GEMM_ALIGN, GEMM_SP2, 0, true>(F.lds + RING_OFF, g, S, E);
+                pg8::EpiSwiGLU8 E{WSP(bf16, WS_P), FF, sc, out8 ? WSP(unsigned char, WS_P) : nullptr, s8, track ? mxw : nullptr, I8_F1 ? WSP(float, WS_RS) : nullptr};
+                pg8::gemm_phase<pg8::EpiSwiGLU8, pg8::StaticOrder, GEMM_ALIGN, GEMM_SP2, 0, I8_F1 ? 2 : 1>(F.lds + RING_OFF, g, S, E);
                 if (track && F.tid == 0) __hip_atomic_fetch_max((unsigned*)(ws + WS_CTL) + CW_WMAX + SL_ACT(s + 1), *mxw, RLX_AGENT);
             } else {
             pg8::Gemm g{WSP(bf16, WS_H), (const bf16*)(wl + (f ? WL_GU2 : WL_GU1)), M, 2 * FF, D, HP}; pg8::StaticOrder S; S.init(M, 2 * FF, F.G, F.bx);
@@ -1201,7 +1241,7 @@
             const float* gpost = A->in[f ? 29 : 5] + (size_t)l * D;
             const float* gpre = f ? (l + 1 < NL ? A->in[1] + (size_t)(l + 1) * D : nullptr) : A->in[6] + (size_t)l * D;
             const bool lastp = (s == 2 * NL - 1);
-            rowpass(F, (s == 0) ? A->in[0] : nullptr, WSP(unsigned short, WS_XH), WSP(unsigned char, WS_XL), WSP(bf16, WS_Y), lastp ? A->out : nullptr, WSP(unsigned short, WS_XH), WSP(unsigned char, WS_XL), gpost, 0.5f, gpre, (gpre && !(f == 1 && s + 1 >= FP8_S0)) ? WSP(bf16, WS_H) : nullptr, ((f == 0 && l >= G8_L0) || (f == 1 && gpre && s + 1 >= FP8_S0)) ? WSP(unsigned char, WS_H8) : nullptr);
+            rowpass(F, (s == 0) ? A->in[0] : nullptr, WSP(unsigned short, WS_XH), WSP(unsigned char, WS_XL), WSP(bf16, WS_Y), lastp ? A->out : nullptr, WSP(unsigned short, WS_XH), WSP(unsigned char, WS_XL), gpost, 0.5f, gpre, (gpre && !(f == 1 && s + 1 >= FP8_S0)) ? WSP(bf16, WS_H) : nullptr, ((f == 0 && l >= G8_L0) || (f == 1 && gpre && s + 1 >= FP8_S0)) ? WSP(unsigned char, WS_H8) : nullptr, (I8_F1 && f == 1 && gpre && s + 1 >= FP8_S0) ? WSP(float, WS_RS) : nullptr);
         PH_END(s == 2 * NL - 1 && rep == REP_RP - 1) }
         if (f == 0) {
             for (int rep = 0; rep < REP_M1; ++rep) { if (rep) --ph;
@@ -1267,7 +1307,7 @@
             PH_END(false) }
             for (int rep = 0; rep < REP_RP; ++rep) { if (rep) --ph;
             PH_BEGIN
-                rowpass(F, nullptr, WSP(unsigned short, WS_XH), WSP(unsigned char, WS_XL), WSP(bf16, WS_Y), nullptr, WSP(unsigned short, WS_XH), WSP(unsigned char, WS_XL), A->in[24] + (size_t)l * D, 1.0f, A->in[25] + (size_t)l * D, 2 * l + 1 >= FP8_S0 ? nullptr : WSP(bf16, WS_H), 2 * l + 1 >= FP8_S0 ? WSP(unsigned char, WS_H8) : nullptr);
+                rowpass(F, nullptr, WSP(unsigned short, WS_XH), WSP(unsigned char, WS_XL), WSP(bf16, WS_Y), nullptr, WSP(unsigned short, WS_XH), WSP(unsigned char, WS_XL), A->in[24] + (size_t)l * D, 1.0f, A->in[25] + (size_t)l * D, 2 * l + 1 >= FP8_S0 ? nullptr : WSP(bf16, WS_H), 2 * l + 1 >= FP8_S0 ? WSP(unsigned char, WS_H8) : nullptr, (I8_F1 && 2 * l + 1 >= FP8_S0) ? WSP(float, WS_RS) : nullptr);
             PH_END(false) }
         }
     }
```

Result: faster. 11.67 ms (-7.0%).
